# Optimization experiments

Measured on AMD Instinct MI355X. Metric: run time of the kernel, lower is better.

The kernel has to match this reference:

```python
"""Two layers of a hybrid decoder trunk with four parallel token mixers merged by
Griffin-style per-channel sigmoid gates, each layer followed by a SwiGLU FFN.

Per layer (pre-RMSNorm residual block):
  h  = RMSNorm(x)
  z  = h @ W_in   (single combined projection, columns partitioned among all
                   head groups of all mixers plus the four branch gates)
  A: DSA-style sparse attention (lightning indexer -> top-k key gather, QK-norm, NoPE)
  B: multi-scale causal pooling mixer (PoolFormer style, windows 2/4/8/16)
  C: chunked causal spatial-gating MLP (gMLP style, chunks of 128)
  D: stick-breaking attention (strictly causal, log-space cumulative sums)
  each branch -> D_MODEL via its own projection, merged as sum_n sigmoid(g_n) * y_n,
  then one output projection; x = x + merged
  x = x + SwiGLU(RMSNorm(x))

Input x: (BATCH, SEQ, D_MODEL) float32.  Output: (BATCH, SEQ, D_MODEL).
"""
import jax, jax.numpy as jnp
from jax import lax
import numpy as np

D_MODEL = 1024
BATCH = 4
SEQ = 4096
DEPTH = 2

N_BRANCH = 4
MIX_WIDTH = D_MODEL // N_BRANCH
EPS = 1e-6
Q_BLOCK = 128

A_HEAD_DIM = 64
A_HEADS = MIX_WIDTH // A_HEAD_DIM
IDX_HEADS = 8
IDX_DIM = 32
TOPK_MAX = 256

POOL_WINDOWS = (2, 4, 8, 16)
POOL_GROUPS = len(POOL_WINDOWS)
POOL_GROUP_DIM = MIX_WIDTH // POOL_GROUPS

GMLP_CHUNK = 128
GMLP_GROUPS = 4
GMLP_GROUP_DIM = MIX_WIDTH // GMLP_GROUPS

SB_HEAD_DIM = 64
SB_HEADS = MIX_WIDTH // SB_HEAD_DIM

D_FF = ((8 * D_MODEL + 3 * 256 - 1) // (3 * 256)) * 256

SPLIT_SIZES = (
    MIX_WIDTH, MIX_WIDTH, MIX_WIDTH,
    IDX_HEADS * IDX_DIM,
    IDX_DIM,
    IDX_HEADS,
    MIX_WIDTH,
    MIX_WIDTH, MIX_WIDTH,
    MIX_WIDTH, MIX_WIDTH, MIX_WIDTH,
    N_BRANCH * D_MODEL,
)
D_IN = sum(SPLIT_SIZES)


def _split_points():
    return [int(c) for c in np.cumsum(np.array(SPLIT_SIZES))[:-1]]


def rms_norm(x, g):
    xf = x.astype(jnp.float32)
    y = xf * lax.rsqrt(jnp.mean(xf * xf, axis=-1, keepdims=True) + EPS)
    return (y * g.astype(jnp.float32)).astype(x.dtype)


def layer_norm(x, g):
    xf = x.astype(jnp.float32)
    mu = jnp.mean(xf, axis=-1, keepdims=True)
    xc = xf - mu
    y = xc * lax.rsqrt(jnp.mean(xc * xc, axis=-1, keepdims=True) + EPS)
    return (y * g.astype(jnp.float32)).astype(x.dtype)


def sparse_indexed_attention(q, k, v, q_idx, k_idx, w_idx, q_norm, k_norm):
    """q,k,v: (B,S,H,Dh); q_idx: (B,S,HI,DI); k_idx: (B,S,DI); w_idx: (B,S,HI).
    Indexer I[t,s] = sum_h w[t,h] relu(q_idx[t,h].k_idx[s]) over causal s<=t;
    each query keeps the top-k keys (k = min(256, L/4)) and attends over the gathered keys."""
    B, S, H, Dh = q.shape
    topk = min(TOPK_MAX, S // 4)
    q = rms_norm(q, q_norm)
    k = rms_norm(k, k_norm)
    scale = Dh ** -0.5
    n_blocks = S // Q_BLOCK
    s_pos = jnp.arange(S)
    k_idx_f = k_idx.astype(jnp.float32)

    def block(i):
        start = i * Q_BLOCK
        qb = lax.dynamic_slice_in_dim(q, start, Q_BLOCK, axis=1)
        qib = lax.dynamic_slice_in_dim(q_idx, start, Q_BLOCK, axis=1).astype(jnp.float32)
        wb = lax.dynamic_slice_in_dim(w_idx, start, Q_BLOCK, axis=1).astype(jnp.float32)
        t_pos = start + jnp.arange(Q_BLOCK)
        head_scores = jax.nn.relu(jnp.einsum('bthd,bsd->bths', qib, k_idx_f))
        idx_score = jnp.einsum('bth,bths->bts', wb, head_scores)
        causal = s_pos[None, :] <= t_pos[:, None]
        idx_score = jnp.where(causal[None], idx_score, -jnp.inf)
        _, sel = lax.top_k(idx_score, topk)
        valid = sel <= t_pos[None, :, None]
        k_sel = jax.vmap(lambda kk, ii: kk[ii])(k, sel)
        v_sel = jax.vmap(lambda vv, ii: vv[ii])(v, sel)
        logits = jnp.einsum('bthd,btkhd->bhtk', qb, k_sel).astype(jnp.float32) * scale
        logits = jnp.where(valid[:, None], logits, -jnp.inf)
        p = jax.nn.softmax(logits, axis=-1).astype(v.dtype)
        return jnp.einsum('bhtk,btkhd->bthd', p, v_sel)

    out = lax.map(block, jnp.arange(n_blocks))
    return out.transpose(1, 0, 2, 3, 4).reshape(B, S, H * Dh)


def multiscale_pool(p, w_grp, scale):
    """p: (B,S,MIX_WIDTH). Group g: causal trailing mean over POOL_WINDOWS[g]
    positions (clipped at the sequence start) minus the token, per-group linear map,
    per-channel scale."""
    B, S, _ = p.shape
    pg = p.reshape(B, S, POOL_GROUPS, POOL_GROUP_DIM).astype(jnp.float32)
    csum = jnp.pad(jnp.cumsum(pg, axis=1), ((0, 0), (1, 0), (0, 0), (0, 0)))
    pos = jnp.arange(S)
    means = []
    for g, w in enumerate(POOL_WINDOWS):
        lo_idx = jnp.maximum(pos + 1 - w, 0)
        cnt = jnp.minimum(pos + 1, w).astype(jnp.float32)
        means.append((csum[:, 1:, g] - csum[:, lo_idx, g]) / cnt[None, :, None])
    pooled = jnp.stack(means, axis=2) - pg
    y = jnp.einsum('bsgc,gcd->bsgd', pooled, w_grp.astype(jnp.float32))
    return (y.reshape(B, S, MIX_WIDTH) * scale.astype(jnp.float32)).astype(p.dtype)


def chunked_spatial_gating(u, v, ln_g, w_s, b_s):
    """u, v: (B,S,MIX_WIDTH). Within chunks of GMLP_CHUNK positions:
    u * (tril(W_s[g]) @ LN(v)_g + b_g) per head group g."""
    B, S, _ = v.shape
    v = layer_norm(v, ln_g)
    vg = v.reshape(B, S // GMLP_CHUNK, GMLP_CHUNK, GMLP_GROUPS, GMLP_GROUP_DIM)
    mask = jnp.tril(jnp.ones((GMLP_CHUNK, GMLP_CHUNK), dtype=w_s.dtype))
    mixed = jnp.einsum('gts,bnsgd->bntgd', w_s * mask[None], vg)
    mixed = mixed + b_s.T[None, None, :, :, None]
    return u * mixed.reshape(B, S, MIX_WIDTH)


def stick_breaking_attention(q, k, v):
    """q,k,v: (B,S,H,Dh). A[t,s] = beta_ts * prod_{s<j<t}(1 - beta_tj), s < t,
    beta = sigmoid(q.k / sqrt(Dh)), computed in log space with reverse cumulative sums."""
    B, S, H, Dh = q.shape
    scale = Dh ** -0.5
    n_blocks = S // Q_BLOCK
    s_pos = jnp.arange(S)

    def block(i):
        start = i * Q_BLOCK
        qb = lax.dynamic_slice_in_dim(q, start, Q_BLOCK, axis=1)
        t_pos = start + jnp.arange(Q_BLOCK)
        z = jnp.einsum('bthd,bshd->bhts', qb, k).astype(jnp.float32) * scale
        strict = (s_pos[None, :] < t_pos[:, None])[None, None]
        log_1m = jnp.where(strict, jax.nn.log_sigmoid(-z), 0.0)
        tail = lax.cumsum(log_1m, axis=3, reverse=True) - log_1m
        a = jnp.where(strict, jnp.exp(jax.nn.log_sigmoid(z) + tail), 0.0)
        return jnp.einsum('bhts,bshd->bthd', a.astype(v.dtype), v)

    out = lax.map(block, jnp.arange(n_blocks))
    return out.transpose(1, 0, 2, 3, 4).reshape(B, S, H * Dh)


def hybrid_mixer(h, w_in, q_norm, k_norm, pool_w, pool_scale,
                 gm_norm, gm_ws, gm_b, w_branch, w_out):
    B, S, _ = h.shape
    z = h @ w_in
    (aq, ak, av, iq, ik, iw, pin, gu, gv, sq, sk, sv, gl) = jnp.split(z, _split_points(), axis=-1)
    o_a = sparse_indexed_attention(
        aq.reshape(B, S, A_HEADS, A_HEAD_DIM), ak.reshape(B, S, A_HEADS, A_HEAD_DIM),
        av.reshape(B, S, A_HEADS, A_HEAD_DIM), iq.reshape(B, S, IDX_HEADS, IDX_DIM),
        ik, iw, q_norm, k_norm)
    o_b = multiscale_pool(pin, pool_w, pool_scale)
    o_c = chunked_spatial_gating(jax.nn.gelu(gu), jax.nn.gelu(gv), gm_norm, gm_ws, gm_b)
    o_d = stick_breaking_attention(
        sq.reshape(B, S, SB_HEADS, SB_HEAD_DIM), sk.reshape(B, S, SB_HEADS, SB_HEAD_DIM),
        sv.reshape(B, S, SB_HEADS, SB_HEAD_DIM))
    o = jnp.stack([o_a, o_b, o_c, o_d], axis=2)
    proj = jnp.einsum('bsnw,nwd->bsnd', o, w_branch)
    gate = jax.nn.sigmoid(gl.astype(jnp.float32)).reshape(B, S, N_BRANCH, D_MODEL)
    merged = jnp.sum(gate.astype(proj.dtype) * proj, axis=2)
    return merged @ w_out


def swiglu_ffn(h, w_gate, w_up, w_down):
    return (jax.nn.silu(h @ w_gate) * (h @ w_up)) @ w_down


def setup_inputs(seed: int = 0) -> dict:
    key = jax.random.key(seed)
    ks = jax.random.split(key, 17)
    f32 = jnp.float32

    def nrm(k, shape, s):
        return jax.random.normal(k, shape, f32) * s

    return {
        "x": nrm(ks[0], (BATCH, SEQ, D_MODEL), 1.0),
        "mix_norm": 1.0 + nrm(ks[1], (DEPTH, D_MODEL), 0.05),
        "w_in": nrm(ks[2], (DEPTH, D_MODEL, D_IN), D_MODEL ** -0.5),
        "attn_q_norm": 1.0 + nrm(ks[3], (DEPTH, A_HEAD_DIM), 0.05),
        "attn_k_norm": 1.0 + nrm(ks[4], (DEPTH, A_HEAD_DIM), 0.05),
        "pool_w": nrm(ks[5], (DEPTH, POOL_GROUPS, POOL_GROUP_DIM, POOL_GROUP_DIM), POOL_GROUP_DIM ** -0.5),
        "pool_scale": 1.0 + nrm(ks[6], (DEPTH, MIX_WIDTH), 0.05),
        "gmlp_norm": 1.0 + nrm(ks[7], (DEPTH, MIX_WIDTH), 0.05),
        "gmlp_w_s": nrm(ks[8], (DEPTH, GMLP_GROUPS, GMLP_CHUNK, GMLP_CHUNK), GMLP_CHUNK ** -0.5),
        "gmlp_b": 1.0 + nrm(ks[9], (DEPTH, GMLP_GROUPS, GMLP_CHUNK), 0.1),
        "w_branch": nrm(ks[10], (DEPTH, N_BRANCH, MIX_WIDTH, D_MODEL), MIX_WIDTH ** -0.5),
        "w_out": nrm(ks[11], (DEPTH, D_MODEL, D_MODEL), D_MODEL ** -0.5),
        "ffn_norm": 1.0 + nrm(ks[12], (DEPTH, D_MODEL), 0.05),
        "w_ffn_gate": nrm(ks[13], (DEPTH, D_MODEL, D_FF), D_MODEL ** -0.5),
        "w_ffn_up": nrm(ks[14], (DEPTH, D_MODEL, D_FF), D_MODEL ** -0.5),
        "w_ffn_down": nrm(ks[15], (DEPTH, D_FF, D_MODEL), D_FF ** -0.5),
    }


def reference(x, mix_norm, w_in, attn_q_norm, attn_k_norm, pool_w, pool_scale,
              gmlp_norm, gmlp_w_s, gmlp_b, w_branch, w_out, ffn_norm,
              w_ffn_gate, w_ffn_up, w_ffn_down):
    for l in range(DEPTH):
        h = rms_norm(x, mix_norm[l])
        x = x + hybrid_mixer(h, w_in[l], attn_q_norm[l], attn_k_norm[l], pool_w[l],
                             pool_scale[l], gmlp_norm[l], gmlp_w_s[l], gmlp_b[l],
                             w_branch[l], w_out[l])
        h = rms_norm(x, ffn_norm[l])
        x = x + swiglu_ffn(h, w_ffn_gate[l], w_ffn_up[l], w_ffn_down[l])
    return x
```

## Files before the change

kernel.hip:

```cpp
#include <hip/hip_runtime.h>
#include <hip/hip_cooperative_groups.h>
#include <cstdio>
#include <cstdint>
namespace pg8 {
#define PG8_LAS __attribute__((address_space(3)))
typedef unsigned short bf16_t;
typedef short bf16x8 __attribute__((ext_vector_type(8)));
typedef float f32x4 __attribute__((ext_vector_type(4)));
typedef unsigned u32x4 __attribute__((ext_vector_type(4)));
constexpr int BM = 256, BK = 64, HALF = 128, HTB = HALF * BK * 2  , STAGE_BYTES = 8 * HTB, NXCD = 8, WGM = 8;

__host__ __device__ __forceinline__ int lds_byte(int r, int c) { const int st = (r >> 4) * 2 + (c >> 5), rr = r & 15, cc = c & 31, ob = rr * 64 + cc * 2; return st * 1024 + (ob ^ (((ob >> 9) & 1) << 5)); }
__host__ __device__ __forceinline__ void stage_rc(int b, int& R, int& C) { const int st = b / 1024, sb = b % 1024, swz = sb ^ (((sb >> 9) & 1) << 5); R = (st >> 1) * 16 + swz / 64; C = (st & 1) * 32 + (swz % 64) / 2; }
__host__ __device__ __forceinline__ int perm32(int rho) { const int n = rho >> 4, i = rho & 15; return 8 * (i >> 2) + 4 * n + (i & 3); }

struct Unit { int pm, pn; };
struct Gemm { const bf16_t* A; const bf16_t* Bt; int M, N, K; };

struct StaticOrder {
    int nM, nN, nwg, G, c;
    __host__ __device__ void init(int M, int N, int G_, int c_) { nM = M / BM; nN = N / BM; nwg = nM * nN; G = G_; c = c_; }
    __host__ __device__ bool next(int i, Unit& u) const {
        const long L = (long)i * G + c; if (L >= nwg) return false;
        int wgid = (int)L; { const int q = nwg / NXCD, r = nwg % NXCD, xcd = wgid % NXCD, off = wgid / NXCD; wgid = (xcd < r ? xcd * (q + 1) : r * (q + 1) + (xcd - r) * q) + off; }
        const int nig = WGM * nN, gid = wgid / nig, fm = gid * WGM, gsz = (nM - fm) < WGM ? (nM - fm) : WGM;
        u.pm = fm + ((wgid % nig) % gsz); u.pn = (wgid % nig) / gsz; return true;
    }
    __device__ __forceinline__ void a_ready(const Unit&) const {}
    __device__ __forceinline__ void done(const Unit&) const {}
};

__device__ __forceinline__ unsigned cvt_pk_bf16(float lo, float hi) { unsigned r; asm volatile("v_cvt_pk_bf16_f32 %0, %1, %2" : "=v"(r) : "v"(lo), "v"(hi)); return r; }
template <class Epi, class Sched, bool ALIGN_EPI = false, bool SP2 = false>
__device__ __forceinline__ void gemm_phase(PG8_LAS unsigned char* lds, const Gemm g, const Sched& S, const Epi& E) {
    int tid_ = threadIdx.x; asm volatile("" : "+v"(tid_)); const int tid = tid_, wid = __builtin_amdgcn_readfirstlane(tid >> 6), lane = tid & 63, wr = wid >> 2, wc = wid & 3, fr = lane & 15, fq = lane >> 4;
    const int K = g.K, nt = K / BK;
    unsigned voffA[2], voffB[2];
#pragma unroll
    for (int i = 0; i < 2; ++i) { int R, C; stage_rc(tid * 16 + i * 8192, R, C); const int Rb = Epi::PERM ? ((R & ~31) + perm32(R & 31)) : R;
        voffA[i] = (unsigned)(R * K + C) * 2u; voffB[i] = (unsigned)(Rb * K + C) * 2u; }
    const size_t kstep = (size_t)(BK * 2);
    const size_t hstep = (size_t)HALF * K * 2;
    const size_t tstep = 2 * hstep;
    const unsigned ldsw = (unsigned)wid * 1024u;
    const int aoff = lds_byte(wr * 64 + fr, fq * 8), boff = lds_byte(wc * 32 + fr, fq * 8);
#define PG8_SA(b, h) (((b) * 2 + (h)) * HTB)
#define PG8_SB(b, h) ((4 + (b) * 2 + (h)) * HTB)
#define PG8_STAGE(bufoff, gbase, voff) do { _Pragma("unroll") for (int _i = 0; _i < 2; ++_i) \
        __builtin_amdgcn_global_load_lds((const unsigned*)((const char*)(gbase) + (voff)[_i]), (PG8_LAS unsigned*)(lds + (bufoff) + ldsw + _i * 8192), 16, 0, 0); } while (0)
#define PG8_LDA(dst, b, h) do { _Pragma("unroll") for (int m = 0; m < 4; ++m) _Pragma("unroll") for (int k = 0; k < 2; ++k) dst[m][k] = *(const PG8_LAS bf16x8*)(lds + PG8_SA(b, h) + aoff + m * 2048 + k * 1024); } while (0)
#define PG8_LDB(dst, b, h) do { _Pragma("unroll") for (int n = 0; n < 2; ++n) _Pragma("unroll") for (int k = 0; k < 2; ++k) dst[n][k] = *(const PG8_LAS bf16x8*)(lds + PG8_SB(b, h) + boff + n * 2048 + k * 1024); } while (0)
#define PG8_MMA(ai, bj, At, Bt) do { __builtin_amdgcn_s_setprio(1); _Pragma("unroll") for (int m = 0; m < 4; ++m) _Pragma("unroll") for (int n = 0; n < 2; ++n) _Pragma("unroll") for (int k = 0; k < 2; ++k) \
        acc[ai][bj][m][n] = __builtin_amdgcn_mfma_f32_16x16x32_bf16(Bt[n][k], At[m][k], acc[ai][bj][m][n], 0, 0, 0); __builtin_amdgcn_s_setprio(0); } while (0)
#define PG8_WAIT_V(n) asm volatile("s_waitcnt vmcnt(" #n ")" ::: "memory")
#define PG8_WAIT_L(n) asm volatile("s_waitcnt lgkmcnt(" #n ")" ::: "memory")
#define PG8_BAR __builtin_amdgcn_s_barrier()
#define PG8_SCHED __builtin_amdgcn_sched_barrier(0)
    Unit cur, nxt; int ui = 0;
    if (!S.next(0, cur)) return;
    f32x4 acc[2][2][4][2];
#pragma unroll
    for (int a = 0; a < 2; ++a)
#pragma unroll
        for (int b = 0; b < 2; ++b)
#pragma unroll
            for (int m = 0; m < 4; ++m)
#pragma unroll
                for (int n = 0; n < 2; ++n) acc[a][b][m][n] = (f32x4){0.f, 0.f, 0.f, 0.f};
    bf16x8 At[4][2], B0[2][2], B1[2][2];
    const char* cA = (const char*)g.A + (size_t)cur.pm * tstep; const char* cB = (const char*)g.Bt + (size_t)cur.pn * tstep;
    S.a_ready(cur);
    if constexpr (SP2) {
        PG8_STAGE(PG8_SB(0, 0), cB, voffB); PG8_STAGE(PG8_SB(0, 1), cB + hstep, voffB); PG8_STAGE(PG8_SA(0, 0), cA, voffA); PG8_STAGE(PG8_SA(0, 1), cA + hstep, voffA);
        if (wr == 1) PG8_BAR;
        PG8_WAIT_V(2); PG8_BAR;
        PG8_STAGE(PG8_SB(1, 0), cB + kstep, voffB); PG8_STAGE(PG8_SA(1, 0), cA + kstep, voffA); PG8_STAGE(PG8_SB(1, 1), cB + hstep + kstep, voffB);
        PG8_WAIT_V(6); PG8_BAR;
    } else {
        PG8_STAGE(PG8_SB(0, 0), cB, voffB); PG8_STAGE(PG8_SA(0, 0), cA, voffA); PG8_STAGE(PG8_SB(0, 1), cB + hstep, voffB); PG8_STAGE(PG8_SA(0, 1), cA + hstep, voffA);
        if (wr == 1) PG8_BAR;
        PG8_WAIT_V(4); PG8_BAR;
        PG8_STAGE(PG8_SB(1, 0), cB + kstep, voffB); PG8_STAGE(PG8_SA(1, 0), cA + kstep, voffA); PG8_STAGE(PG8_SB(1, 1), cB + hstep + kstep, voffB);
        PG8_WAIT_V(6); PG8_BAR;
    }
    for (;;) {
        const bool has_next = S.next(ui + 1, nxt);
        const char* nA = has_next ? (const char*)g.A + (size_t)nxt.pm * tstep : cA; const char* nB = has_next ? (const char*)g.Bt + (size_t)nxt.pn * tstep : cB;
        for (int t = 0; t < nt; t += 2) {
            if constexpr (Epi::HOOK) { if (t != 0 && (t & 3) == 0) E.hook(acc, cur, (t >> 2) - 1, wr, wc, fr, fq); }
            const bool last = (t == nt - 2);
            const char* a1 = cA + (size_t)(t + 1) * kstep;
            const char* a2 = last ? nA : cA + (size_t)(t + 2) * kstep; const char* b2 = last ? nB : cB + (size_t)(t + 2) * kstep;
            const char* a3 = a2 + kstep; const char* b3 = b2 + kstep;
            if (last && has_next) S.a_ready(nxt);
            if constexpr (SP2) {
            PG8_LDB(B0, 0, 0); PG8_LDB(B1, 0, 1); PG8_SCHED; PG8_LDA(At, 0, 0); PG8_STAGE(PG8_SA(1, 1), a1 + hstep, voffA);
            PG8_WAIT_V(8); PG8_WAIT_L(0); PG8_BAR; PG8_MMA(0, 0, At, B0); PG8_MMA(0, 1, At, B1); PG8_BAR; PG8_SCHED;
            PG8_LDA(At, 0, 1); PG8_STAGE(PG8_SB(0, 0), b2, voffB); PG8_STAGE(PG8_SB(0, 1), b2 + hstep, voffB); PG8_STAGE(PG8_SA(0, 0), a2, voffA);
            PG8_WAIT_V(8); PG8_WAIT_L(0); PG8_BAR; PG8_MMA(1, 0, At, B0); PG8_MMA(1, 1, At, B1); PG8_BAR; PG8_SCHED;
            PG8_LDB(B0, 1, 0); PG8_LDB(B1, 1, 1); PG8_SCHED; PG8_LDA(At, 1, 0); PG8_STAGE(PG8_SA(0, 1), a2 + hstep, voffA);
            PG8_WAIT_V(8); PG8_WAIT_L(0); PG8_BAR; PG8_MMA(0, 0, At, B0); PG8_MMA(0, 1, At, B1); PG8_BAR; PG8_SCHED;
            PG8_LDA(At, 1, 1); PG8_STAGE(PG8_SB(1, 0), b3, voffB); PG8_STAGE(PG8_SB(1, 1), b3 + hstep, voffB); PG8_STAGE(PG8_SA(1, 0), a3, voffA);
            PG8_WAIT_V(8); PG8_WAIT_L(0); PG8_BAR; PG8_MMA(1, 0, At, B0); PG8_MMA(1, 1, At, B1); PG8_BAR; PG8_SCHED;
            } else {
            PG8_LDB(B0, 0, 0); PG8_SCHED; PG8_LDA(At, 0, 0); PG8_STAGE(PG8_SA(1, 1), a1 + hstep, voffA);
            PG8_WAIT_L(8); PG8_BAR; PG8_WAIT_L(0); PG8_MMA(0, 0, At, B0); PG8_BAR; PG8_SCHED;
            PG8_LDB(B1, 0, 1); PG8_STAGE(PG8_SB(0, 0), b2, voffB);
            PG8_BAR; PG8_WAIT_L(0); PG8_MMA(0, 1, At, B1); PG8_BAR;
            PG8_LDA(At, 0, 1); PG8_STAGE(PG8_SA(0, 0), a2, voffA);
            PG8_BAR; PG8_WAIT_L(0); PG8_MMA(1, 0, At, B0); PG8_BAR; PG8_SCHED;
            PG8_STAGE(PG8_SB(0, 1), b2 + hstep, voffB);
            PG8_WAIT_V(6); PG8_BAR; PG8_MMA(1, 1, At, B1); PG8_BAR;
            PG8_LDB(B0, 1, 0); PG8_SCHED; PG8_LDA(At, 1, 0); PG8_STAGE(PG8_SA(0, 1), a2 + hstep, voffA);
            PG8_WAIT_L(8); PG8_BAR; PG8_WAIT_L(0); PG8_MMA(0, 0, At, B0); PG8_BAR; PG8_SCHED;
            PG8_LDB(B1, 1, 1); PG8_STAGE(PG8_SB(1, 0), b3, voffB);
            PG8_BAR; PG8_WAIT_L(0); PG8_MMA(0, 1, At, B1); PG8_BAR;
            PG8_LDA(At, 1, 1); PG8_STAGE(PG8_SA(1, 0), a3, voffA);
            PG8_BAR; PG8_WAIT_L(0); PG8_MMA(1, 0, At, B0); PG8_BAR; PG8_SCHED;
            PG8_STAGE(PG8_SB(1, 1), b3 + hstep, voffB);
            PG8_WAIT_V(6); PG8_BAR; PG8_MMA(1, 1, At, B1); PG8_BAR;
            }
        }
        if constexpr (ALIGN_EPI) { if (wr == 0) PG8_BAR; }
        if constexpr (!Epi::AFTER_DRAIN) { E(acc, cur, wr, wc, fr, fq); S.done(cur); }
        if (!has_next) break;
#pragma unroll
        for (int a = 0; a < 2; ++a)
#pragma unroll
            for (int b = 0; b < 2; ++b)
#pragma unroll
                for (int m = 0; m < 4; ++m)
#pragma unroll
                    for (int n = 0; n < 2; ++n) acc[a][b][m][n] = (f32x4){0.f, 0.f, 0.f, 0.f};
        cur = nxt; cA = nA; cB = nB; ++ui;
        if constexpr (ALIGN_EPI) { if (wr == 1) PG8_BAR; }
    }
    PG8_WAIT_V(0);
    if constexpr (!ALIGN_EPI) { if (wr == 0) PG8_BAR; }
    PG8_BAR;
    if constexpr (Epi::AFTER_DRAIN) { E.fused(acc, cur, wr, wc, fr, fq, lds, wid, lane); S.done(cur); }
#undef PG8_SA
#undef PG8_SB
#undef PG8_STAGE
#undef PG8_LDA
#undef PG8_LDB
#undef PG8_MMA
#undef PG8_WAIT_V
#undef PG8_WAIT_L
#undef PG8_BAR
#undef PG8_SCHED
}
}
namespace cg = cooperative_groups;
using pg8::bf16_t; using pg8::bf16x8; using pg8::f32x4; using pg8::u32x4; using pg8::Unit; using pg8::cvt_pk_bf16;
typedef unsigned u32x2 __attribute__((ext_vector_type(2)));
#define LAS __attribute__((address_space(3)))
#define LDS_WAIT() asm volatile("s_waitcnt lgkmcnt(0)" ::: "memory")

constexpr int M_ = 16384, DM = 1024, SEQ = 4096, DFF = 2816, DIN = 6696, NINP = 6912;
constexpr float EPSN = 1e-6f;
constexpr float LOG2E = 1.4426950408889634f, LN2 = 0.6931471805599453f;
constexpr float C2 = 0.125f * LOG2E;

constexpr size_t MiB = (size_t)1 << 20;
constexpr size_t WS_WIN = 1 * MiB;
constexpr size_t WS_WB = WS_WIN + (size_t)NINP * 1024 * 2;
constexpr size_t WS_WOUT = WS_WB + 2 * MiB;
constexpr size_t WS_WGU = WS_WOUT + 2 * MiB;
constexpr size_t WS_WD = WS_WGU + 11 * MiB;
constexpr size_t WS_WP = WS_WD + (size_t)1024 * 2816 * 2;
constexpr size_t WS_WS = WS_WP + 32768;
static_assert(WS_WS + 131072 <= 36 * MiB, "weights region");
constexpr size_t WS_XN = 36 * MiB;
constexpr size_t WS_R1 = 68 * MiB;
constexpr size_t WS_G = WS_R1, WS_KA = WS_R1 + 64 * MiB, WS_VTA = WS_KA + 8 * MiB, WS_IQ = WS_VTA + 8 * MiB;
constexpr size_t WS_S = 156 * MiB;
constexpr size_t WS_PIN = WS_S, WS_GU = WS_S + 8 * MiB, WS_GV = WS_S + 16 * MiB, WS_SQ = WS_S + 24 * MiB, WS_SK = WS_S + 32 * MiB,
                 WS_VTS = WS_S + 40 * MiB, WS_QA = WS_S + 48 * MiB, WS_MASK = WS_S + 56 * MiB, WS_IK = 220 * MiB, WS_IW = 221 * MiB, WS_OCAT = 222 * MiB  , WS_END = 254 * MiB;

__device__ __forceinline__ float bf2f(unsigned short v) { return __uint_as_float((unsigned)v << 16); }
__device__ __forceinline__ float bflo(unsigned v) { return __uint_as_float(v << 16); }
__device__ __forceinline__ float bfhi(unsigned v) { return __uint_as_float(v & 0xffff0000u); }
__device__ __forceinline__ unsigned short f2bf(float f) { return (unsigned short)(cvt_pk_bf16(f, 0.f) & 0xffffu); }
__device__ __forceinline__ float sigmoidf_(float x) { return __builtin_amdgcn_rcpf(1.f + __builtin_amdgcn_exp2f(-x * LOG2E)); }
__device__ __forceinline__ float gelu_tanh(float x) { const float u = 0.7978845608028654f * (x + 0.044715f * x * x * x); return x * __builtin_amdgcn_rcpf(1.f + __builtin_amdgcn_exp2f(-2.f * LOG2E * u)); }
__device__ __forceinline__ f32x4 mfma16(bf16x8 a, bf16x8 b, f32x4 c) { return __builtin_amdgcn_mfma_f32_16x16x32_bf16(a, b, c, 0, 0, 0); }
__device__ __forceinline__ bf16x8 mk8(unsigned a, unsigned b, unsigned c, unsigned d) { u32x4 v = {a, b, c, d}; return __builtin_bit_cast(bf16x8, v); }

struct EpiIn {
    static constexpr bool PERM = true, AFTER_DRAIN = false, HOOK = false;
    unsigned char* ws; const float *qn, *kn;
    __device__ __forceinline__ void operator()(const f32x4 (&acc)[2][2][4][2], const Unit& u, int wr, int wc, int fr, int fq) const {
        bf16_t* const QA = (bf16_t*)(ws + WS_QA); bf16_t* const KA = (bf16_t*)(ws + WS_KA); bf16_t* const VTA = (bf16_t*)(ws + WS_VTA); bf16_t* const IQ = (bf16_t*)(ws + WS_IQ);
        bf16_t* const PIN = (bf16_t*)(ws + WS_PIN); bf16_t* const GU = (bf16_t*)(ws + WS_GU); bf16_t* const GV = (bf16_t*)(ws + WS_GV); bf16_t* const SQ = (bf16_t*)(ws + WS_SQ);
        bf16_t* const SK = (bf16_t*)(ws + WS_SK); bf16_t* const VTS = (bf16_t*)(ws + WS_VTS); bf16_t* const IK = (bf16_t*)(ws + WS_IK); float* const IW = (float*)(ws + WS_IW); unsigned char* const G = ws + WS_G;
        const int pn = u.pn; const int row0 = u.pm * 256 + wr * 64 + fr; const int cl = wc * 32 + 8 * fq;
        if (pn >= 11) {
            unsigned char* gp = G + (size_t)row0 * 4096 + (pn - 11) * 256 + cl;
#pragma unroll
            for (int ai = 0; ai < 2; ++ai)
#pragma unroll
                for (int m = 0; m < 4; ++m)
#pragma unroll
                    for (int bj = 0; bj < 2; ++bj) {
                        unsigned w2[2];
#pragma unroll
                        for (int n = 0; n < 2; ++n) { const f32x4 v = acc[ai][bj][m][n]; unsigned pk = 0;
#pragma unroll
                            for (int i = 0; i < 4; ++i) { const unsigned qv = (unsigned)(sigmoidf_(v[i]) * 255.f + 0.5f); pk |= qv << (8 * i); }
                            w2[n] = pk; }
                        *(u32x2*)(gp + (size_t)(ai * 128 + m * 16) * 4096 + bj * 128) = (u32x2){w2[0], w2[1]};
                    }
            return;
        }
        if (pn <= 1) {
            const float* gw = pn == 0 ? qn : kn; const float sc = pn == 0 ? C2 : 1.f; bf16_t* T = pn == 0 ? QA : KA;
            f32x4 gv[2][2];
#pragma unroll
            for (int bj = 0; bj < 2; ++bj)
#pragma unroll
                for (int n = 0; n < 2; ++n) gv[bj][n] = *(const f32x4*)(gw + bj * 32 + 8 * fq + 4 * n);
#pragma unroll
            for (int ai = 0; ai < 2; ++ai)
#pragma unroll
                for (int m = 0; m < 4; ++m) {
                    float ss = 0.f;
#pragma unroll
                    for (int bj = 0; bj < 2; ++bj)
#pragma unroll
                        for (int n = 0; n < 2; ++n) { const f32x4 v = acc[ai][bj][m][n]; ss += (v[0] * v[0] + v[1] * v[1]) + (v[2] * v[2] + v[3] * v[3]); }
                    ss += __shfl_xor(ss, 16); ss += __shfl_xor(ss, 32);
                    const float rinv = __builtin_amdgcn_rsqf(ss * (1.f / 64.f) + EPSN) * sc;
                    bf16_t* rp = T + (size_t)(row0 + ai * 128 + m * 16) * 256 + wc * 64 + 8 * fq;
#pragma unroll
                    for (int bj = 0; bj < 2; ++bj) { const f32x4 v0 = acc[ai][bj][m][0] * gv[bj][0] * rinv, v1 = acc[ai][bj][m][1] * gv[bj][1] * rinv;
                        u32x4 w; w.x = cvt_pk_bf16(v0[0], v0[1]); w.y = cvt_pk_bf16(v0[2], v0[3]); w.z = cvt_pk_bf16(v1[0], v1[1]); w.w = cvt_pk_bf16(v1[2], v1[3]);
                        *(u32x4*)(rp + bj * 32) = w; }
                }
            return;
        }
        if (pn == 2 || pn == 9) {
            bf16_t* T = pn == 2 ? VTA : VTS;
#pragma unroll
            for (int ai = 0; ai < 2; ++ai)
#pragma unroll
                for (int m = 0; m < 4; ++m) { const int row = row0 + ai * 128 + m * 16; const int b = row >> 12, t = row & 4095;
#pragma unroll
                    for (int bj = 0; bj < 2; ++bj)
#pragma unroll
                        for (int n = 0; n < 2; ++n) { const f32x4 v = acc[ai][bj][m][n];
#pragma unroll
                            for (int i = 0; i < 4; ++i) T[((size_t)b * 256 + bj * 128 + cl + 4 * n + i) * 4096 + t] = f2bf(v[i]); }
                }
            return;
        }
        if (pn == 10) {
            if (wc == 0) {
#pragma unroll
                for (int ai = 0; ai < 2; ++ai)
#pragma unroll
                    for (int m = 0; m < 4; ++m) { const f32x4 v0 = acc[ai][0][m][0], v1 = acc[ai][0][m][1];
                        u32x4 w; w.x = cvt_pk_bf16(v0[0], v0[1]); w.y = cvt_pk_bf16(v0[2], v0[3]); w.z = cvt_pk_bf16(v1[0], v1[1]); w.w = cvt_pk_bf16(v1[2], v1[3]);
                        *(u32x4*)(IK + (size_t)(row0 + ai * 128 + m * 16) * 32 + 8 * fq) = w; }
            } else if (wc == 1 && fq == 0) {
#pragma unroll
                for (int ai = 0; ai < 2; ++ai)
#pragma unroll
                    for (int m = 0; m < 4; ++m) { float* p = IW + (size_t)(row0 + ai * 128 + m * 16) * 8; *(f32x4*)p = acc[ai][0][m][0]; *(f32x4*)(p + 4) = acc[ai][0][m][1]; }
            }
            return;
        }
        {
            bf16_t* T = pn == 3 ? IQ : pn == 4 ? PIN : pn == 5 ? GU : pn == 6 ? GV : pn == 7 ? SQ : SK;
            const bool act = (pn == 5 || pn == 6); const float sc = pn == 7 ? 0.125f : 1.f;
#pragma unroll
            for (int ai = 0; ai < 2; ++ai)
#pragma unroll
                for (int m = 0; m < 4; ++m) { bf16_t* rp = T + (size_t)(row0 + ai * 128 + m * 16) * 256 + cl;
#pragma unroll
                    for (int bj = 0; bj < 2; ++bj) { f32x4 v0 = acc[ai][bj][m][0] * sc, v1 = acc[ai][bj][m][1] * sc;
                        if (act) {
#pragma unroll
                            for (int i = 0; i < 4; ++i) { v0[i] = gelu_tanh(v0[i]); v1[i] = gelu_tanh(v1[i]); } }
                        u32x4 w; w.x = cvt_pk_bf16(v0[0], v0[1]); w.y = cvt_pk_bf16(v0[2], v0[3]); w.z = cvt_pk_bf16(v1[0], v1[1]); w.w = cvt_pk_bf16(v1[2], v1[3]);
                        *(u32x4*)(rp + bj * 128) = w; }
                }
        }
    }
};

struct EpiMerge {
    static constexpr bool PERM = true, AFTER_DRAIN = false, HOOK = true;
    const unsigned char* G; bf16_t* MG;
    __device__ __forceinline__ void hook(f32x4 (&acc)[2][2][4][2], const Unit& u, int s, int wr, int wc, int fr, int fq) const {
        const int row0 = u.pm * 256 + wr * 64 + fr; const int col0 = u.pn * 256 + wc * 32 + 8 * fq;
        const unsigned char* gp0 = G + (size_t)row0 * 4096 + s * 1024 + col0;
#pragma unroll
        for (int ai = 0; ai < 2; ++ai)
#pragma unroll
            for (int m = 0; m < 4; ++m) {
#pragma unroll
                for (int bj = 0; bj < 2; ++bj) { const unsigned char* gp = gp0 + (size_t)(ai * 128 + m * 16) * 4096 + bj * 128;
                    const u32x2 ga = *(const u32x2*)gp, gb = *(const u32x2*)(gp + 1024);
#pragma unroll
                    for (int i = 0; i < 4; ++i) {
                        const float a0 = fmaxf((float)((ga.x >> (8 * i)) & 255u), 1.f), b0 = fmaxf((float)((gb.x >> (8 * i)) & 255u), 1.f);
                        const float a1 = fmaxf((float)((ga.y >> (8 * i)) & 255u), 1.f), b1 = fmaxf((float)((gb.y >> (8 * i)) & 255u), 1.f);
                        acc[ai][bj][m][0][i] *= a0 * __builtin_amdgcn_rcpf(b0); acc[ai][bj][m][1][i] *= a1 * __builtin_amdgcn_rcpf(b1); }
                }
                asm volatile("" ::: "memory"); }
    }
    __device__ __forceinline__ void operator()(const f32x4 (&acc)[2][2][4][2], const Unit& u, int wr, int wc, int fr, int fq) const {
        const int row0 = u.pm * 256 + wr * 64 + fr; const int col0 = u.pn * 256 + wc * 32 + 8 * fq;
        const unsigned char* gp0 = G + (size_t)row0 * 4096 + 3 * 1024 + col0; bf16_t* mp0 = MG + (size_t)row0 * 1024 + col0;
#pragma unroll
        for (int ai = 0; ai < 2; ++ai)
#pragma unroll
            for (int m = 0; m < 4; ++m) {
#pragma unroll
                for (int bj = 0; bj < 2; ++bj) { const size_t ro = (size_t)(ai * 128 + m * 16);
                    const u32x2 gb = *(const u32x2*)(gp0 + ro * 4096 + bj * 128);
                    f32x4 v0 = acc[ai][bj][m][0], v1 = acc[ai][bj][m][1];
#pragma unroll
                    for (int i = 0; i < 4; ++i) { v0[i] *= fmaxf((float)((gb.x >> (8 * i)) & 255u), 1.f) * (1.f / 255.f); v1[i] *= fmaxf((float)((gb.y >> (8 * i)) & 255u), 1.f) * (1.f / 255.f); }
                    u32x4 w; w.x = cvt_pk_bf16(v0[0], v0[1]); w.y = cvt_pk_bf16(v0[2], v0[3]); w.z = cvt_pk_bf16(v1[0], v1[1]); w.w = cvt_pk_bf16(v1[2], v1[3]);
                    *(u32x4*)(mp0 + ro * 1024 + bj * 128) = w; }
                asm volatile("" ::: "memory"); }
    }
};

struct EpiResid {
    static constexpr bool PERM = true, AFTER_DRAIN = false, HOOK = false;
    const float* base; float* out;
    __device__ __forceinline__ void operator()(const f32x4 (&acc)[2][2][4][2], const Unit& u, int wr, int wc, int fr, int fq) const {
        const int row0 = u.pm * 256 + wr * 64 + fr; const int col0 = u.pn * 256 + wc * 32 + 8 * fq;
#pragma unroll
        for (int ai = 0; ai < 2; ++ai)
#pragma unroll
            for (int m = 0; m < 4; ++m) { const size_t off = (size_t)(row0 + ai * 128 + m * 16) * 1024 + col0;
#pragma unroll
                for (int bj = 0; bj < 2; ++bj) { const f32x4 b0 = *(const f32x4*)(base + off + bj * 128), b1 = *(const f32x4*)(base + off + bj * 128 + 4);
                    *(f32x4*)(out + off + bj * 128) = b0 + acc[ai][bj][m][0]; *(f32x4*)(out + off + bj * 128 + 4) = b1 + acc[ai][bj][m][1]; }
                asm volatile("" ::: "memory"); }
    }
};

struct EpiSwiGLU {
    static constexpr bool PERM = true, AFTER_DRAIN = false, HOOK = false;
    bf16_t* ACT;
    __device__ __forceinline__ void operator()(const f32x4 (&acc)[2][2][4][2], const Unit& u, int wr, int wc, int fr, int fq) const {
        const int row0 = u.pm * 256 + wr * 64 + fr; const int f0 = u.pn * 128 + wc * 32 + 8 * fq;
#pragma unroll
        for (int ai = 0; ai < 2; ++ai)
#pragma unroll
            for (int m = 0; m < 4; ++m) { f32x4 r[2];
#pragma unroll
                for (int n = 0; n < 2; ++n) { const f32x4 g = acc[ai][0][m][n], up = acc[ai][1][m][n];
#pragma unroll
                    for (int i = 0; i < 4; ++i) r[n][i] = g[i] * sigmoidf_(g[i]) * up[i]; }
                u32x4 w; w.x = cvt_pk_bf16(r[0][0], r[0][1]); w.y = cvt_pk_bf16(r[0][2], r[0][3]); w.z = cvt_pk_bf16(r[1][0], r[1][1]); w.w = cvt_pk_bf16(r[1][2], r[1][3]);
                *(u32x4*)(ACT + (size_t)(row0 + ai * 128 + m * 16) * DFF + f0) = w; }
    }
};

__device__ __forceinline__ void cvt_item(const float* src, int ld, int col0, int nvalid, int K, bf16_t* WT, int dst_row0, int kb, LAS float* scr, int lane) {
    const int k0 = 64 * kb, c = lane & 31;
#pragma unroll 8
    for (int i = 0; i < 32; ++i) { const int kk = 2 * i + (lane >> 5); float v = 0.f; if (c < nvalid) v = src[(size_t)(k0 + kk) * ld + col0 + c]; scr[kk * 33 + c] = v; }
    LDS_WAIT();
    const int c8 = lane & 7;
#pragma unroll
    for (int j = 0; j < 4; ++j) { const int n = (lane >> 3) + 8 * j; const LAS float* s = scr + (8 * c8) * 33 + n;
        u32x4 o; o.x = cvt_pk_bf16(s[0 * 33], s[1 * 33]); o.y = cvt_pk_bf16(s[2 * 33], s[3 * 33]); o.z = cvt_pk_bf16(s[4 * 33], s[5 * 33]); o.w = cvt_pk_bf16(s[6 * 33], s[7 * 33]);
        *(u32x4*)(WT + (size_t)(dst_row0 + n) * K + k0 + 8 * c8) = o; }
    LDS_WAIT();
}
__device__ __forceinline__ float wave_sum(float v) {
#pragma unroll
    for (int o = 1; o < 64; o <<= 1) v += __shfl_xor(v, o);
    return v;
}
__device__ __forceinline__ float wave_max(float v) {
#pragma unroll
    for (int o = 1; o < 64; o <<= 1) v = fmaxf(v, __shfl_xor(v, o));
    return v;
}
__device__ __forceinline__ void rmsnorm_rows(const float* xs, const float* gamma, bf16_t* XN, int gw, int ngw, int lane) {
    f32x4 gm[4];
#pragma unroll
    for (int j = 0; j < 4; ++j) gm[j] = *(const f32x4*)(gamma + 4 * lane + 256 * j);
    for (int m = gw; m < M_; m += ngw) {
        const f32x4* xr = (const f32x4*)(xs + (size_t)m * DM) + lane; f32x4 v[4]; float s = 0.f;
#pragma unroll
        for (int j = 0; j < 4; ++j) { v[j] = xr[64 * j]; s += (v[j].x * v[j].x + v[j].y * v[j].y) + (v[j].z * v[j].z + v[j].w * v[j].w); }
        const float r = __builtin_amdgcn_rsqf(wave_sum(s) * (1.f / DM) + EPSN);
        u32x2* o8 = (u32x2*)(XN + (size_t)m * DM) + lane;
#pragma unroll
        for (int j = 0; j < 4; ++j) { const f32x4 y = v[j] * r * gm[j]; o8[64 * j] = (u32x2){cvt_pk_bf16(y.x, y.y), cvt_pk_bf16(y.z, y.w)}; }
    }
}

struct Ptrs {
    const float *w_in, *qn, *kn, *pool_w, *pool_scale, *gm_norm, *gm_ws, *gm_b, *w_branch, *w_out, *w_gate, *w_up, *w_down;
};

__device__ __forceinline__ void convert_weights(const Ptrs& P, unsigned char* ws, LAS float* scr, int gw, int ngw, int lane, int gtid, int ngt) {
    bf16_t* WinT = (bf16_t*)(ws + WS_WIN); bf16_t* WbT = (bf16_t*)(ws + WS_WB); bf16_t* WoutT = (bf16_t*)(ws + WS_WOUT); bf16_t* WguT = (bf16_t*)(ws + WS_WGU);
    bf16_t* WdT = (bf16_t*)(ws + WS_WD); bf16_t* WpT = (bf16_t*)(ws + WS_WP); bf16_t* Wtril = (bf16_t*)(ws + WS_WS);
    constexpr int I_A = 216 * 16, I_B = 512, I_C = 512, I_D = 176 * 16, I_E = 32 * 44, I_F = 8, NIT = I_A + I_B + I_C + I_D + I_E + I_F;
    for (int it = gw; it < NIT; it += ngw) {
        int r = it;
        if (r < I_A) { const int rb = r >> 4, kb = r & 15, tile = rb >> 3, sub = rb & 7; int col0, nv = 32;
            if (tile <= 1) col0 = tile * 256 + (sub & 3) * 64 + (sub >> 2) * 32;
            else if (tile == 2) col0 = 512 + sub * 32;
            else if (tile == 3) col0 = 768 + sub * 32;
            else if (tile <= 9) col0 = 1064 + (tile - 4) * 256 + sub * 32;
            else if (tile == 10) { col0 = sub == 0 ? 1024 : 1056; nv = sub == 0 ? 32 : (sub == 1 ? 8 : 0); }
            else col0 = 2600 + (tile - 11) * 256 + sub * 32;
            cvt_item(P.w_in, DIN, col0, nv, 1024, WinT, rb * 32, kb, scr, lane); continue; }
        r -= I_A;
        if (r < I_B) { const int rb = r >> 4, kb = r & 15; cvt_item(P.w_branch, 1024, rb * 32, 32, 1024, WbT, rb * 32, kb, scr, lane); continue; }
        r -= I_B;
        if (r < I_C) { const int rb = r >> 4, kb = r & 15; cvt_item(P.w_out, 1024, rb * 32, 32, 1024, WoutT, rb * 32, kb, scr, lane); continue; }
        r -= I_C;
        if (r < I_D) { const int rb = r >> 4, kb = r & 15, tile = rb >> 3, sub = rb & 7;
            cvt_item((sub >> 2) ? P.w_up : P.w_gate, DFF, tile * 128 + (sub & 3) * 32, 32, 1024, WguT, rb * 32, kb, scr, lane); continue; }
        r -= I_D;
        if (r < I_E) { const int rb = r / 44, kb = r % 44; cvt_item(P.w_down, 1024, rb * 32, 32, DFF, WdT, rb * 32, kb, scr, lane); continue; }
        r -= I_E;
        { const int gp = r >> 1, rb = r & 1; cvt_item(P.pool_w + gp * 4096, 64, rb * 32, 32, 64, WpT + gp * 4096, rb * 32, 0, scr, lane); }
    }
    for (int e = gtid; e < 4 * 128 * 128; e += ngt) { const int s = e & 127, t = (e >> 7) & 127; Wtril[e] = (s <= t) ? f2bf(P.gm_ws[e]) : (unsigned short)0; }
}

__device__ __forceinline__ unsigned mono_key(float s) { const unsigned b = __float_as_uint(s); return b ^ ((unsigned)((int)b >> 31) | 0x80000000u); }

#define wr_lane(dst, sval, ln) asm volatile("s_nop 4\n\tv_writelane_b32 %0, %1, %2\n\ts_nop 1" : "+v"(dst) : "s"(sval), "n"(ln))
template <int NBLK> __device__ __forceinline__ unsigned a1_bisect(const unsigned (&v)[64]) {
    unsigned prefix = 0u;
#pragma unroll 1
    for (int bit = 31; bit >= 0; --bit) {
        const unsigned cand = prefix | (1u << bit);
        int cnt = 0;
#pragma unroll
        for (int blk = 0; blk < NBLK; ++blk) {
            unsigned long long bl[8];
#pragma unroll
            for (int k = 0; k < 8; ++k) bl[k] = __ballot(v[blk * 8 + k] >= cand);
            __builtin_amdgcn_sched_barrier(0);
#pragma unroll
            for (int k = 0; k < 8; ++k) cnt += __builtin_popcountll(bl[k]);
            __builtin_amdgcn_sched_barrier(0);
        }
        if (cnt >= 256) { prefix = cand; if (cnt == 256) break; }
    }
    return prefix;
}
constexpr int A1_ROWF = 4100;
__device__ __forceinline__ void phase_a1(unsigned char* lds, const bf16_t* IQ, const bf16_t* IK, const float* IW, unsigned short* MASK, int tid, int bid, int G) {
    const int lane = tid & 63, w = __builtin_amdgcn_readfirstlane(tid >> 6), q = lane & 15, g = lane >> 4;
    unsigned* keys = (unsigned*)lds;
#ifndef REP_A1X
#define REP_A1X 1
#endif
    for (int L2 = bid; L2 < 1024 * REP_A1X; L2 += G) {
        const int L = L2 & 1023;
        const int b = L >> 8, c = L & 255, qg = (b & 1) ? 255 - c : c;
        const int row0 = b * SEQ + qg * 16;
        const int nreg = (qg >> 2) + 1;
        if (qg <= 15) {
#pragma unroll
            for (int half = 0; half < 2; ++half) { const int qq = half * 8 + w; const int t = qg * 16 + qq; unsigned mlo = 0u, mhi = 0u;
#pragma unroll
                for (int r = 0; r < 4; ++r) { const unsigned long long bal = __ballot(64 * r + lane <= t);
                    wr_lane(mlo, (unsigned)bal, r); wr_lane(mhi, (unsigned)(bal >> 32), r); }
                if (lane < nreg) *(u32x2*)(MASK + (size_t)(row0 + qq) * 256 + 4 * lane) = (u32x2){mlo, mhi}; }
            continue;
        }
        unsigned u[128];
        {
            bf16x8 iqf[8]; float wv[8];
#pragma unroll
            for (int h = 0; h < 8; ++h) iqf[h] = *(const bf16x8*)(IQ + (size_t)(row0 + q) * 256 + h * 32 + 8 * g);
            { const f32x4 a = *(const f32x4*)(IW + (size_t)(row0 + q) * 8), bq = *(const f32x4*)(IW + (size_t)(row0 + q) * 8 + 4);
              wv[0] = a[0]; wv[1] = a[1]; wv[2] = a[2]; wv[3] = a[3]; wv[4] = bq[0]; wv[5] = bq[1]; wv[6] = bq[2]; wv[7] = bq[3]; }
#ifndef REP_SC
#define REP_SC 1
#endif
#pragma unroll 1
            for (int rs_ = 0; rs_ < REP_SC; ++rs_)
#pragma unroll
            for (int blk = 0; blk < 8; ++blk) {
                if (32 * blk + w <= qg) {
                    bf16x8 kf[4];
#pragma unroll
                    for (int ii = 0; ii < 4; ++ii) { const int kt = 8 * (4 * blk + ii) + w; kf[ii] = *(const bf16x8*)(IK + (size_t)(b * SEQ + kt * 16 + q) * 32 + 8 * g); }
#pragma unroll
                    for (int ii = 0; ii < 4; ++ii) { const int i = 4 * blk + ii; const int kt = 8 * i + w;
                        f32x4 s = {0.f, 0.f, 0.f, 0.f};
#pragma unroll
                        for (int h = 0; h < 8; ++h) { const f32x4 a = mfma16(kf[ii], iqf[h], (f32x4){0.f, 0.f, 0.f, 0.f});
#pragma unroll
                            for (int j = 0; j < 4; ++j) s[j] = __builtin_fmaf(wv[h], fmaxf(a[j], 0.f), s[j]); }
#pragma unroll
                        for (int j = 0; j < 4; ++j) { unsigned uu = mono_key(s[j]); if (kt > qg || (kt == qg && (4 * g + j) > q)) uu = 0u; u[4 * i + j] = uu; }
                    }
                } else {
#pragma unroll
                    for (int r = 0; r < 16; ++r) u[16 * blk + r] = 0u;
                }
            }
        }
#pragma unroll 1
        for (int half = 0; half < 2; ++half) {
            if ((q >> 3) == half) {
                unsigned* krow = keys + (q & 7) * A1_ROWF + 4 * g;
#pragma unroll
                for (int i = 0; i < 32; ++i) { const int kt = 8 * i + w; if (kt <= qg) *(u32x4*)(krow + kt * 16) = (u32x4){u[4 * i], u[4 * i + 1], u[4 * i + 2], u[4 * i + 3]}; }
            }
            __syncthreads();
            {
                const int qq = half * 8 + w; const unsigned* krow = keys + w * A1_ROWF + lane; const int nkeys = (qg + 1) * 16;
                unsigned v[64];
#pragma unroll
                for (int blk = 0; blk < 8; ++blk) {
                    if (nreg > blk * 8) {
#pragma unroll
                        for (int r = blk * 8; r < blk * 8 + 8; ++r) { const unsigned x = krow[64 * r]; v[r] = (64 * r + lane < nkeys) ? x : 0u; }
                    } else {
#pragma unroll
                        for (int r = blk * 8; r < blk * 8 + 8; ++r) v[r] = 0u;
                    }
                }
                unsigned prefix;
                switch ((nreg + 7) >> 3) {
                    case 1: prefix = a1_bisect<1>(v); break; case 2: prefix = a1_bisect<2>(v); break; case 3: prefix = a1_bisect<3>(v); break; case 4: prefix = a1_bisect<4>(v); break;
                    case 5: prefix = a1_bisect<5>(v); break; case 6: prefix = a1_bisect<6>(v); break; case 7: prefix = a1_bisect<7>(v); break; default: prefix = a1_bisect<8>(v); break;
                }
                const unsigned thr = prefix > 1u ? prefix : 1u;
                unsigned mlo = 0u, mhi = 0u;
#pragma unroll
                for (int r = 0; r < 64; ++r) { const unsigned long long bal = __ballot(v[r] >= thr);
                    wr_lane(mlo, (unsigned)bal, r); wr_lane(mhi, (unsigned)(bal >> 32), r); }
                if (lane < nreg) *(u32x2*)(MASK + (size_t)(row0 + qq) * 256 + 4 * lane) = (u32x2){mlo, mhi};
            }
            __syncthreads();
        }
    }
}

__device__ __forceinline__ void phase_a2(unsigned char* lds, const bf16_t* QA, bf16_t* OA, const bf16_t* KA, const bf16_t* VTA, const unsigned short* MASK,
                                         const float* qn, const float* kn, int tid, int bid, int G) {
    const int lane = tid & 63, w = __builtin_amdgcn_readfirstlane(tid >> 6), q = lane & 15, g = lane >> 4;
    bf16_t* Kt = (bf16_t*)lds;
    bf16_t* Vt = (bf16_t*)(lds + 2 * 64 * 72 * 2);
    const float msh = LOG2E * 8.f * wave_max(fabsf(qn[lane])) * wave_max(fabsf(kn[lane])) * 1.02f + 0.25f;
    const int srow = tid >> 3, sch = tid & 7;
    for (int L = bid; L < 512; L += G) {
        const int jj = L >> 8, c = L & 255, bh = c >> 4, qb = jj ? 31 - (c & 15) : (c & 15);
        const int b = bh >> 2, h = bh & 3;
        const int qgw = qb * 8 + w;
        const int row0 = b * SEQ + qb * 128 + 16 * w;
        bf16x8 qf[2];
#pragma unroll
        for (int hf = 0; hf < 2; ++hf) qf[hf] = *(const bf16x8*)(QA + (size_t)(row0 + q) * 256 + h * 64 + hf * 32 + 8 * g);
        const unsigned short* mrow = MASK + (size_t)(row0 + q) * 256;
        const int nsteps = 2 * qb + 2;
        const bf16_t* ksrc = KA + (size_t)(b * SEQ + srow) * 256 + h * 64 + sch * 8;
        const bf16_t* vsrc = VTA + (size_t)(b * 256 + h * 64 + srow) * SEQ + sch * 8;
        u32x4 kreg = *(const u32x4*)ksrc, vreg = *(const u32x4*)vsrc;
        *(u32x4*)(Kt + srow * 72 + sch * 8) = kreg; *(u32x4*)(Vt + srow * 72 + sch * 8) = vreg;
        u32x2 mcur = *(const u32x2*)mrow, mnext = mcur;
        f32x4 o[4]; float lsum = 0.f;
#pragma unroll
        for (int d = 0; d < 4; ++d) o[d] = (f32x4){0.f, 0.f, 0.f, 0.f};
        __syncthreads();
        for (int st = 0; st < nsteps; ++st) {
            const int buf = st & 1; const bool more = st + 1 < nsteps;
            if (more) { kreg = *(const u32x4*)(ksrc + (size_t)(st + 1) * 64 * 256); vreg = *(const u32x4*)(vsrc + (st + 1) * 64); mnext = *(const u32x2*)(mrow + (st + 1) * 4); }
            const bf16_t* kb_ = Kt + buf * 64 * 72; const bf16_t* vb_ = Vt + buf * 64 * 72;
#pragma unroll
            for (int p = 0; p < 2; ++p) {
                const int kt0 = st * 4 + 2 * p;
                if (kt0 <= qgw) {
                    const unsigned mw = p ? mcur.y : mcur.x;
                    const unsigned nib0 = (mw >> (4 * g)) & 15u, nib1 = (kt0 + 1 <= qgw) ? ((mw >> (16 + 4 * g)) & 15u) : 0u;
                    const bf16_t* kr0 = kb_ + (p * 32 + q) * 72 + 8 * g; const bf16_t* kr1 = kr0 + 16 * 72;
                    f32x4 a0 = mfma16(*(const bf16x8*)kr0, qf[0], (f32x4){0.f, 0.f, 0.f, 0.f}); a0 = mfma16(*(const bf16x8*)(kr0 + 32), qf[1], a0);
                    f32x4 a1 = mfma16(*(const bf16x8*)kr1, qf[0], (f32x4){0.f, 0.f, 0.f, 0.f}); a1 = mfma16(*(const bf16x8*)(kr1 + 32), qf[1], a1);
                    float p0[4], p1[4];
#pragma unroll
                    for (int j = 0; j < 4; ++j) { p0[j] = ((nib0 >> j) & 1u) ? __builtin_amdgcn_exp2f(a0[j] - msh) : 0.f; p1[j] = ((nib1 >> j) & 1u) ? __builtin_amdgcn_exp2f(a1[j] - msh) : 0.f; }
                    lsum += ((p0[0] + p0[1]) + (p0[2] + p0[3])) + ((p1[0] + p1[1]) + (p1[2] + p1[3]));
                    const bf16x8 pf = mk8(cvt_pk_bf16(p0[0], p0[1]), cvt_pk_bf16(p0[2], p0[3]), cvt_pk_bf16(p1[0], p1[1]), cvt_pk_bf16(p1[2], p1[3]));
#pragma unroll
                    for (int d = 0; d < 4; ++d) { const bf16_t* vr = vb_ + (d * 16 + q) * 72 + p * 32 + 4 * g;
                        const u32x2 lo = *(const u32x2*)vr, hi = *(const u32x2*)(vr + 16);
                        o[d] = mfma16(mk8(lo.x, lo.y, hi.x, hi.y), pf, o[d]); }
                }
            }
            if (more) { *(u32x4*)(Kt + (buf ^ 1) * 64 * 72 + srow * 72 + sch * 8) = kreg; *(u32x4*)(Vt + (buf ^ 1) * 64 * 72 + srow * 72 + sch * 8) = vreg; }
            __syncthreads();
            mcur = mnext;
        }
        lsum += __shfl_xor(lsum, 16); lsum += __shfl_xor(lsum, 32);
        const float inv = 1.f / lsum;
#pragma unroll
        for (int d = 0; d < 4; ++d) { const f32x4 v = o[d] * inv;
            *(u32x2*)(OA + (size_t)(row0 + q) * 1024 + h * 64 + d * 16 + 4 * g) = (u32x2){cvt_pk_bf16(v[0], v[1]), cvt_pk_bf16(v[2], v[3])}; }
    }
}

__device__ __forceinline__ void phase_b(const bf16_t* PIN, const bf16_t* WpT, const float* pscale, bf16_t* OB, int gw, int ngw, int lane) {
    const int q = lane & 15, g4 = lane >> 4;
    for (int L = gw; L < 4096; L += ngw) {
        const int gp = L >> 10, tg = L & 1023; const int row = tg * 16 + q; const int t = row & (SEQ - 1);
        const int win = 2 << gp; const int cnt = (t + 1 < win) ? t + 1 : win; const float inv = 1.f / (float)cnt;
        f32x4 acc[4];
#pragma unroll
        for (int d = 0; d < 4; ++d) acc[d] = (f32x4){0.f, 0.f, 0.f, 0.f};
#pragma unroll
        for (int ch = 0; ch < 2; ++ch) {
            const bf16_t* p = PIN + (size_t)row * 256 + gp * 64 + ch * 32 + 8 * g4;
            u32x4 wv[16];
#pragma unroll
            for (int i = 0; i < 16; ++i) { wv[i] = (u32x4){0u, 0u, 0u, 0u}; if (i < win && i <= t) wv[i] = *(const u32x4*)(p - (size_t)i * 256); }
            float own[8], sum[8];
            own[0] = bflo(wv[0].x); own[1] = bfhi(wv[0].x); own[2] = bflo(wv[0].y); own[3] = bfhi(wv[0].y); own[4] = bflo(wv[0].z); own[5] = bfhi(wv[0].z); own[6] = bflo(wv[0].w); own[7] = bfhi(wv[0].w);
#pragma unroll
            for (int k = 0; k < 8; ++k) sum[k] = own[k];
#pragma unroll
            for (int i = 1; i < 16; ++i) { const u32x4 v = wv[i];
                sum[0] += bflo(v.x); sum[1] += bfhi(v.x); sum[2] += bflo(v.y); sum[3] += bfhi(v.y); sum[4] += bflo(v.z); sum[5] += bfhi(v.z); sum[6] += bflo(v.w); sum[7] += bfhi(v.w); }
            float pl[8];
#pragma unroll
            for (int k = 0; k < 8; ++k) pl[k] = sum[k] * inv - own[k];
            const bf16x8 bfr = mk8(cvt_pk_bf16(pl[0], pl[1]), cvt_pk_bf16(pl[2], pl[3]), cvt_pk_bf16(pl[4], pl[5]), cvt_pk_bf16(pl[6], pl[7]));
#pragma unroll
            for (int d = 0; d < 4; ++d) { const bf16x8 afr = *(const bf16x8*)(WpT + gp * 4096 + (d * 16 + q) * 64 + ch * 32 + 8 * g4); acc[d] = mfma16(afr, bfr, acc[d]); }
        }
#pragma unroll
        for (int d = 0; d < 4; ++d) { const int d0 = d * 16 + 4 * g4; const f32x4 sc = *(const f32x4*)(pscale + gp * 64 + d0); const f32x4 v = acc[d] * sc;
            *(u32x2*)(OB + (size_t)row * 1024 + gp * 64 + d0) = (u32x2){cvt_pk_bf16(v[0], v[1]), cvt_pk_bf16(v[2], v[3])}; }
    }
}

__device__ __forceinline__ void phase_c(unsigned char* lds, const bf16_t* GV, const bf16_t* GU, bf16_t* OC, const float* gamma, const bf16_t* Wtril, const float* gbias, int tid, int bid, int G) {
    bf16_t* LT = (bf16_t*)lds;
    const int lane = tid & 63, w = __builtin_amdgcn_readfirstlane(tid >> 6), q = lane & 15, g4 = lane >> 4;
    for (int L = bid; L < 512; L += G) {
        const int gp = L & 3, chk = L >> 2; const int R0 = chk * 128;
        {
            const int row = tid >> 2, part = tid & 3;
            const bf16_t* src = GV + (size_t)(R0 + row) * 256 + part * 64;
            float x[64];
#pragma unroll
            for (int k8 = 0; k8 < 8; ++k8) { const u32x4 v = *(const u32x4*)(src + 8 * k8);
                x[8 * k8 + 0] = bflo(v.x); x[8 * k8 + 1] = bfhi(v.x); x[8 * k8 + 2] = bflo(v.y); x[8 * k8 + 3] = bfhi(v.y); x[8 * k8 + 4] = bflo(v.z); x[8 * k8 + 5] = bfhi(v.z); x[8 * k8 + 6] = bflo(v.w); x[8 * k8 + 7] = bfhi(v.w); }
            float s = 0.f;
#pragma unroll
            for (int k = 0; k < 64; ++k) s += x[k];
            s += __shfl_xor(s, 1); s += __shfl_xor(s, 2);
            const float mean = s * (1.f / 256.f); float ss = 0.f;
#pragma unroll
            for (int k = 0; k < 64; ++k) { const float dd = x[k] - mean; ss += dd * dd; }
            ss += __shfl_xor(ss, 1); ss += __shfl_xor(ss, 2);
            const float rstd = __builtin_amdgcn_rsqf(ss * (1.f / 256.f) + EPSN);
            if (part == gp) {
#pragma unroll
                for (int k4 = 0; k4 < 16; ++k4) { const f32x4 gm = *(const f32x4*)(gamma + gp * 64 + 4 * k4);
#pragma unroll
                    for (int i = 0; i < 4; ++i) LT[(4 * k4 + i) * 136 + row] = f2bf((x[4 * k4 + i] - mean) * rstd * gm[i]); }
            }
        }
        __syncthreads();
        {
            f32x4 acc[4];
#pragma unroll
            for (int d = 0; d < 4; ++d) acc[d] = (f32x4){0.f, 0.f, 0.f, 0.f};
            const int t = 16 * w + q; const int nsb = ((16 * w + 15) >> 5) + 1;
            for (int sb = 0; sb < nsb; ++sb) {
                const bf16x8 bfr = *(const bf16x8*)(Wtril + ((size_t)gp * 128 + t) * 128 + sb * 32 + 8 * g4);
#pragma unroll
                for (int d = 0; d < 4; ++d) { const bf16x8 afr = *(const bf16x8*)(LT + (d * 16 + q) * 136 + sb * 32 + 8 * g4); acc[d] = mfma16(afr, bfr, acc[d]); }
            }
            const float bias = gbias[gp * 128 + t];
#pragma unroll
            for (int d = 0; d < 4; ++d) { const size_t eo = (size_t)(R0 + t) * 256 + gp * 64 + d * 16 + 4 * g4; const u32x2 uu = *(const u32x2*)(GU + eo);
                const float r0 = bflo(uu.x) * (acc[d][0] + bias), r1 = bfhi(uu.x) * (acc[d][1] + bias), r2 = bflo(uu.y) * (acc[d][2] + bias), r3 = bfhi(uu.y) * (acc[d][3] + bias);
                *(u32x2*)(OC + (size_t)(R0 + t) * 1024 + gp * 64 + d * 16 + 4 * g4) = (u32x2){cvt_pk_bf16(r0, r1), cvt_pk_bf16(r2, r3)}; }
        }
        __syncthreads();
    }
}

__device__ __forceinline__ void sb_tile(const f32x4 z, int kbase, int tq, int g, float& carry, float (&a)[4]) {
    float lm[4]; bool msk[4];
#pragma unroll
    for (int j = 0; j < 4; ++j) { msk[j] = (kbase + 4 * g + j) >= tq;
        const float e = __builtin_amdgcn_exp2f(-fabsf(z[j]) * LOG2E); const float sp = fmaxf(z[j], 0.f) + __builtin_amdgcn_logf(1.f + e) * LN2;
        lm[j] = msk[j] ? 0.f : -sp; }
    const float suf2 = lm[3], suf1 = lm[3] + lm[2], suf0 = suf1 + lm[1]; const float T = suf0 + lm[0];
    const float x16 = __shfl_xor(T, 16); const float Pp = T + x16; const float Qq = __shfl_xor(Pp, 32);
    const float Sg = ((g & 1) ? 0.f : x16) + ((g & 2) ? 0.f : Qq);
    const float base = carry + Sg;
    const float tl[4] = {base + suf0, base + suf1, base + suf2, base};
#pragma unroll
    for (int j = 0; j < 4; ++j) a[j] = msk[j] ? 0.f : __builtin_amdgcn_exp2f((z[j] + lm[j] + tl[j]) * LOG2E);
    carry += Pp + Qq;
}
__device__ __forceinline__ void phase_d(const bf16_t* SQ, bf16_t* OD, const bf16_t* SK, const bf16_t* VTS, int gw, int ngw, int lane) {
    const int q = lane & 15, g = lane >> 4;
    for (int L = gw; L < 4096; L += ngw) {
        const int qg = L & 255, bh = L >> 8, b = bh >> 2, h = bh & 3;
        const int row0 = b * SEQ + qg * 16; const int tq = qg * 16 + q;
        bf16x8 qf[2];
#pragma unroll
        for (int hf = 0; hf < 2; ++hf) qf[hf] = *(const bf16x8*)(SQ + (size_t)(row0 + q) * 256 + h * 64 + hf * 32 + 8 * g);
        f32x4 o[4];
#pragma unroll
        for (int d = 0; d < 4; ++d) o[d] = (f32x4){0.f, 0.f, 0.f, 0.f};
        float carry = 0.f;
        for (int pp = qg >> 1; pp >= 0; --pp) {
            const int kt0 = 2 * pp, kt1 = kt0 + 1;
            float a0[4], a1[4];
            if (kt1 <= qg) {
                const bf16_t* kr = SK + (size_t)(b * SEQ + kt1 * 16 + q) * 256 + h * 64 + 8 * g;
                f32x4 z = mfma16(*(const bf16x8*)kr, qf[0], (f32x4){0.f, 0.f, 0.f, 0.f}); z = mfma16(*(const bf16x8*)(kr + 32), qf[1], z);
                sb_tile(z, kt1 * 16, tq, g, carry, a1);
            } else {
#pragma unroll
                for (int j = 0; j < 4; ++j) a1[j] = 0.f;
            }
            {
                const bf16_t* kr = SK + (size_t)(b * SEQ + kt0 * 16 + q) * 256 + h * 64 + 8 * g;
                f32x4 z = mfma16(*(const bf16x8*)kr, qf[0], (f32x4){0.f, 0.f, 0.f, 0.f}); z = mfma16(*(const bf16x8*)(kr + 32), qf[1], z);
                sb_tile(z, kt0 * 16, tq, g, carry, a0);
            }
            const bf16x8 pf = mk8(cvt_pk_bf16(a0[0], a0[1]), cvt_pk_bf16(a0[2], a0[3]), cvt_pk_bf16(a1[0], a1[1]), cvt_pk_bf16(a1[2], a1[3]));
#pragma unroll
            for (int d = 0; d < 4; ++d) { const bf16_t* vr = VTS + (size_t)(b * 256 + h * 64 + d * 16 + q) * SEQ + kt0 * 16 + 4 * g;
                const u32x2 lo = *(const u32x2*)vr, hi = *(const u32x2*)(vr + 16);
                o[d] = mfma16(mk8(lo.x, lo.y, hi.x, hi.y), pf, o[d]); }
            if (__all(carry < -104.f)) break;
        }
#pragma unroll
        for (int d = 0; d < 4; ++d) *(u32x2*)(OD + (size_t)(row0 + q) * 1024 + h * 64 + d * 16 + 4 * g) = (u32x2){cvt_pk_bf16(o[d][0], o[d][1]), cvt_pk_bf16(o[d][2], o[d][3])};
    }
}

#define XB_TMO      128
#define XB_XCNT(j)  (256  + 64 * (j))
#define XB_XSUB(j)  (1280 + 64 * (j))
#define XB_XGEN(j)  (2304 + 64 * (j))
#define XB_TOP      3328
#define XB_TOPGEN   3392
#define XCD_BAR_WORDS 3456
#define XB_SPIN_CAP (1u << 18)

__device__ __forceinline__ unsigned xb_ld(unsigned* p)              { return __hip_atomic_load(p, __ATOMIC_RELAXED, __HIP_MEMORY_SCOPE_AGENT); }
__device__ __forceinline__ unsigned xb_add(unsigned* p, unsigned v) { return __hip_atomic_fetch_add(p, v, __ATOMIC_RELAXED, __HIP_MEMORY_SCOPE_AGENT); }
__device__ __forceinline__ unsigned xb_xcc_id() { return (unsigned)__builtin_amdgcn_s_getreg((3 << 11) | 20) & 0xFu; }
#define XB_SPIN(cond, bar) do { unsigned _sp = 0; while (cond) { __builtin_amdgcn_s_sleep(1); \
    if ((++_sp & 255u) == 0u) { if (xb_ld(&(bar)[XB_TMO])) break; if (_sp > XB_SPIN_CAP) { atomicAdd(&(bar)[XB_TMO], 1u); break; } } } } while (0)

struct XcdBarrier {
    unsigned* bar; unsigned x;
    volatile LAS unsigned* st;
};

__device__ __forceinline__ XcdBarrier xcd_barrier_post(unsigned* bar, volatile LAS unsigned* st) {
    XcdBarrier b; b.bar = bar; b.x = xb_xcc_id(); b.st = st;
    if (threadIdx.x == 0) (void)xb_add(&bar[XB_XCNT(b.x)], 1u);
    return b;
}
__device__ __forceinline__ void xcd_barrier_complete(unsigned* bar, unsigned x, unsigned& nloc, unsigned& nx) {
    const unsigned G = gridDim.x * gridDim.y * gridDim.z;
    unsigned sum, cnt, mine, sp = 0u;
    for (;;) {
        sum = 0u; cnt = 0u; mine = 0u;
#pragma unroll
        for (unsigned j = 0; j < 16; ++j) { const unsigned c = xb_ld(&bar[XB_XCNT(j)]); sum += c; cnt += (c > 0u) ? 1u : 0u; mine = (j == x) ? c : mine; }
        if (sum == G) break;
        __builtin_amdgcn_s_sleep(1);
        if ((++sp & 255u) == 0u) { if (xb_ld(&bar[XB_TMO])) break; if (sp > XB_SPIN_CAP) { atomicAdd(&bar[XB_TMO], 1u); break; } }
    }
    nloc = mine > 0u ? mine : 1u; nx = cnt > 0u ? cnt : 1u;
}

__device__ __forceinline__ void xcd_barrier(const XcdBarrier& b) {
    asm volatile("s_waitcnt vmcnt(0)" ::: "memory");
    __syncthreads();
    if (threadIdx.x == 0) {
        unsigned* bar = b.bar;
        __builtin_amdgcn_s_waitcnt(0);
        unsigned nloc = b.st[0], nx = b.st[1];
        if (nloc == 0u) { xcd_barrier_complete(bar, b.x, nloc, nx); b.st[0] = nloc; b.st[1] = nx; }
        const unsigned old = xb_add(&bar[XB_XSUB(b.x)], 1u);
        const unsigned gen = old / nloc;
        if (old + 1u == (gen + 1u) * nloc) {
            __builtin_amdgcn_fence(__ATOMIC_RELEASE, "agent");
            asm volatile("s_waitcnt vmcnt(0)" ::: "memory");
            const unsigned og = xb_add(&bar[XB_TOP], 1u);
            const unsigned tg = og / nx;
            if (og + 1u == (tg + 1u) * nx) xb_add(&bar[XB_TOPGEN], 1u);
            else XB_SPIN(xb_ld(&bar[XB_TOPGEN]) == tg, bar);
            __builtin_amdgcn_fence(__ATOMIC_ACQUIRE, "agent");
            xb_add(&bar[XB_XGEN(b.x)], 1u);
            asm volatile("s_waitcnt vmcnt(0)" ::: "memory");
        } else {
            XB_SPIN(xb_ld(&bar[XB_XGEN(b.x)]) == gen, bar);
            __builtin_amdgcn_fence(__ATOMIC_ACQUIRE, "agent");
            asm volatile("s_waitcnt vmcnt(0)" ::: "memory");
        }
    }
    __syncthreads();
}

#ifndef REP_P0
#define REP_P0 1
#endif
#ifndef REP_P1
#define REP_P1 1
#endif
#ifndef REP_A1
#define REP_A1 1
#endif
#ifndef REP_BCD
#define REP_BCD 1
#endif
#ifndef REP_A2
#define REP_A2 1
#endif
#ifndef REP_MG
#define REP_MG 1
#endif
#ifndef REP_UP
#define REP_UP 1
#endif
#ifndef REP_WO
#define REP_WO 1
#endif
#ifndef REP_N2
#define REP_N2 1
#endif
#ifndef REP_DN
#define REP_DN 1
#endif
#ifndef REP_B
#define REP_B 1
#endif
#ifndef REP_C
#define REP_C 1
#endif
#ifndef REP_D
#define REP_D 1
#endif
#ifndef REP_SYNC
#define REP_SYNC 1
#endif
#define GSYNC() do { _Pragma("unroll 1") for (int r_ = 0; r_ < REP_SYNC; ++r_) xcd_barrier(bar); } while (0)
#define REPEAT(n) _Pragma("unroll 1") for (int rep_ = 0; rep_ < (n); ++rep_)
struct Args { const float* in[16]; float* out; unsigned char* ws; };
constexpr int LDS_BYTES = 147456;
__device__ __forceinline__ unsigned char* opq(unsigned char* p) { asm volatile("" : "+s"(p)); return p; }
__device__ __forceinline__ int opq_tid() { int t = threadIdx.x; asm volatile("" : "+v"(t)); return t; }
#define WSB(T, off) ((T*)(ws + (off)))
constexpr int PTAB_OFF = 147456 - 512, BST_OFF = 147456 - 64;
__device__ __forceinline__ void* ldp(PG8_LAS unsigned char* ldsl, int i) {
    unsigned off = PTAB_OFF + 8 * i; asm volatile("" : "+v"(off));
    const unsigned long long v = *(volatile LAS unsigned long long*)(ldsl + off);
    const unsigned lo = __builtin_amdgcn_readfirstlane((unsigned)v), hi = __builtin_amdgcn_readfirstlane((unsigned)(v >> 32));
    return (void*)(((unsigned long long)hi << 32) | lo);
}

__global__ void __launch_bounds__(512, 2) fwd_kernel(Args a) {
    extern __shared__ __attribute__((aligned(16))) unsigned char lds[];
    cg::grid_group grid = cg::this_grid();
    PG8_LAS unsigned char* ldsl = (PG8_LAS unsigned char*)lds;
    if (a.ws == nullptr) grid.sync();
    if (threadIdx.x == 0) { ((volatile LAS unsigned*)(ldsl + BST_OFF))[0] = 0u; ((volatile LAS unsigned*)(ldsl + BST_OFF))[1] = 0u; }
    if (threadIdx.x == 0) { LAS unsigned long long* tb = (LAS unsigned long long*)(ldsl + PTAB_OFF);
#pragma unroll
        for (int i = 0; i < 16; ++i) tb[i] = (unsigned long long)a.in[i];
        tb[16] = (unsigned long long)a.out; tb[17] = (unsigned long long)a.ws; }
    __syncthreads();
    XcdBarrier bar = xcd_barrier_post((unsigned*)a.ws + 1024, (volatile LAS unsigned*)(ldsl + BST_OFF));
#define INP(i) ((const float*)ldp(ldsl, (i)))
#define OUTP ((float*)ldp(ldsl, 16))
#define WSP ((unsigned char*)ldp(ldsl, 17))

#define PHASE_VARS unsigned char* ws = WSP; int bid = blockIdx.x; asm volatile("" : "+s"(bid)); int G = gridDim.x; asm volatile("" : "+s"(G)); \
    const int tid = opq_tid(), lane = tid & 63, wave = __builtin_amdgcn_readfirstlane(tid >> 6); const int gw = bid * 8 + wave, ngw = G * 8; (void)ws; (void)lane; (void)gw; (void)ngw;
#pragma unroll 1
    for (int l = 0; l < 2; ++l) {
        REPEAT(REP_P0) {
            PHASE_VARS
#ifndef NO_CVT
            Ptrs P;
            P.w_in = INP(2) + (size_t)l * DM * DIN; P.qn = INP(3) + l * 64; P.kn = INP(4) + l * 64; P.pool_w = INP(5) + l * 4 * 64 * 64; P.pool_scale = INP(6) + l * 256;
            P.gm_norm = INP(7) + l * 256; P.gm_ws = INP(8) + l * 4 * 128 * 128; P.gm_b = INP(9) + l * 4 * 128; P.w_branch = INP(10) + (size_t)l * 4 * 256 * 1024;
            P.w_out = INP(11) + (size_t)l * 1024 * 1024; P.w_gate = INP(13) + (size_t)l * DM * DFF; P.w_up = INP(14) + (size_t)l * DM * DFF; P.w_down = INP(15) + (size_t)l * DFF * DM;
            convert_weights(P, ws, (LAS float*)(ldsl + wave * 8448), gw, ngw, lane, bid * 512 + tid, G * 512);
#endif
            rmsnorm_rows(l == 0 ? INP(0) : OUTP, INP(1) + l * DM, WSB(bf16_t, WS_XN), gw, ngw, lane);
        }
        GSYNC();
        REPEAT(REP_P1) {
            PHASE_VARS
            pg8::Gemm g{WSB(bf16_t, WS_XN), WSB(bf16_t, WS_WIN), M_, NINP, DM}; pg8::StaticOrder S; S.init(M_, NINP, G, bid);
            EpiIn E{ws, INP(3) + l * 64, INP(4) + l * 64};
#ifndef NO_G1
            pg8::gemm_phase<EpiIn, pg8::StaticOrder, true, true>(ldsl, g, S, E);
#endif
        }
        GSYNC();
        REPEAT(REP_A1) {
            PHASE_VARS
#ifndef NO_A1
            phase_a1(lds, WSB(bf16_t, WS_IQ), WSB(bf16_t, WS_IK), WSB(float, WS_IW), WSB(unsigned short, WS_MASK), tid, bid, G);
#endif
            __syncthreads();
        }
        REPEAT(REP_BCD) {
        REPEAT(REP_C) {
            PHASE_VARS
#ifndef NO_C
            phase_c(lds, WSB(bf16_t, WS_GV), WSB(bf16_t, WS_GU), WSB(bf16_t, WS_OCAT) + 512, INP(7) + l * 256, WSB(bf16_t, WS_WS), INP(9) + l * 4 * 128, tid, bid, G);
#endif
        }
        REPEAT(REP_B) {
            PHASE_VARS
#ifndef NO_B
            phase_b(WSB(bf16_t, WS_PIN), WSB(bf16_t, WS_WP), INP(6) + l * 256, WSB(bf16_t, WS_OCAT) + 256, gw, ngw, lane);
#endif
        }
        REPEAT(REP_D) {
            PHASE_VARS
#ifndef NO_D
            phase_d(WSB(bf16_t, WS_SQ), WSB(bf16_t, WS_OCAT) + 768, WSB(bf16_t, WS_SK), WSB(bf16_t, WS_VTS), gw, ngw, lane);
#endif
        }
        }
        GSYNC();
        REPEAT(REP_A2) {
            PHASE_VARS
#ifndef NO_A2
            phase_a2(lds, WSB(bf16_t, WS_QA), WSB(bf16_t, WS_OCAT), WSB(bf16_t, WS_KA), WSB(bf16_t, WS_VTA), WSB(unsigned short, WS_MASK), INP(3) + l * 64, INP(4) + l * 64, tid, bid, G);
#endif
        }
        GSYNC();
        REPEAT(REP_MG) {
            PHASE_VARS
            pg8::Gemm g{WSB(bf16_t, WS_OCAT), WSB(bf16_t, WS_WB), M_, DM, DM}; pg8::StaticOrder S; S.init(M_, DM, G, bid);
            EpiMerge E{ws + WS_G, WSB(bf16_t, WS_XN)};
#ifndef NO_G2
            pg8::gemm_phase<EpiMerge, pg8::StaticOrder, true, true>(ldsl, g, S, E);
#endif
        }
        GSYNC();
        REPEAT(REP_WO) {
            PHASE_VARS
            pg8::Gemm g{WSB(bf16_t, WS_XN), WSB(bf16_t, WS_WOUT), M_, DM, DM}; pg8::StaticOrder S; S.init(M_, DM, G, bid);
            EpiResid E{l == 0 ? INP(0) : OUTP, rep_ == REP_WO - 1 ? OUTP : WSB(float, WS_S)};
#ifndef NO_G3
            pg8::gemm_phase<EpiResid, pg8::StaticOrder, true, true>(ldsl, g, S, E);
#endif
        }
        GSYNC();
        REPEAT(REP_N2) {
            PHASE_VARS
            rmsnorm_rows(OUTP, INP(12) + l * DM, WSB(bf16_t, WS_XN), gw, ngw, lane);
        }
        GSYNC();
        REPEAT(REP_UP) {
            PHASE_VARS
            pg8::Gemm g{WSB(bf16_t, WS_XN), WSB(bf16_t, WS_WGU), M_, 2 * DFF, DM}; pg8::StaticOrder S; S.init(M_, 2 * DFF, G, bid);
            EpiSwiGLU E{WSB(bf16_t, WS_R1)};
#ifndef NO_G4
            pg8::gemm_phase<EpiSwiGLU, pg8::StaticOrder, true, true>(ldsl, g, S, E);
#endif
        }
        GSYNC();
        REPEAT(REP_DN) {
            PHASE_VARS
            pg8::Gemm g{WSB(bf16_t, WS_R1), WSB(bf16_t, WS_WD), M_, DM, DFF}; pg8::StaticOrder S; S.init(M_, DM, G, bid);
            float* o = OUTP; EpiResid E{o, rep_ == REP_DN - 1 ? o : WSB(float, WS_S)};
#ifndef NO_G3
            pg8::gemm_phase<EpiResid, pg8::StaticOrder, true, true>(ldsl, g, S, E);
#endif
        }
        if (l == 0) GSYNC();
    }
}

extern "C" void kernel_launch(void* const* d_in, const int* in_sizes, int n_in, void* d_out, int out_size, void* d_ws, size_t ws_size, hipStream_t stream) {
    static int grid_blocks = 0;
    if (grid_blocks == 0) {
        if (n_in != 16 || out_size != M_ * DM || ws_size < WS_END) { fprintf(stderr, "kernel_launch: unexpected shapes (n_in %d out %d ws %zu)\n", n_in, out_size, ws_size); grid_blocks = -1; return; }
        int dev = 0, cus = 0, per_cu = 0;
        hipGetDevice(&dev);
        hipDeviceGetAttribute(&cus, hipDeviceAttributeMultiprocessorCount, dev);
        hipFuncSetAttribute((const void*)fwd_kernel, hipFuncAttributeMaxDynamicSharedMemorySize, LDS_BYTES);
        if (hipOccupancyMaxActiveBlocksPerMultiprocessor(&per_cu, (const void*)fwd_kernel, 512, LDS_BYTES) != hipSuccess || per_cu < 1) per_cu = 1;
        (void)hipGetLastError();
        grid_blocks = cus;
    }
    if (grid_blocks < 0) return;
    Args a{};
    for (int i = 0; i < 16; ++i) a.in[i] = (const float*)d_in[i];
    a.out = (float*)d_out; a.ws = (unsigned char*)d_ws;
    if (hipMemsetAsync(d_ws, 0, 65536, stream) != hipSuccess) { fprintf(stderr, "kernel_launch: memset failed\n"); return; }
    void* args[] = {&a};
    hipError_t e = hipLaunchCooperativeKernel((const void*)fwd_kernel, dim3(grid_blocks), dim3(512), args, LDS_BYTES, stream);
    if (e != hipSuccess) fprintf(stderr, "cooperative launch failed: %s (grid %d)\n", hipGetErrorString(e), grid_blocks);
}
```

Baseline: 2.081 ms.

## Fold RMSNorm into GEMM weights and epilogues, drop standalone norm passes

The norm gains are folded into the converted W_in and gate/up weights. The per-row rsqrt is now applied in the GEMM epilogues, using sum-of-squares that the residual epilogues accumulate atomically while they also write a bf16 copy of x. This removes the separate rmsnorm grid-sync phases. It also changes the indexer top-k: scoring blocks widen to 8, causal masking of keys is dropped, and ties are broken explicitly. The sparse attention bias is folded into the MFMA initial accumulator. Risks include atomic float ordering nondeterminism, bf16 rounding of unnormalized x, and reliance on masked/zeroed keys behaving as before.

```diff
diff --git a/kernel.hip b/kernel.hip
--- a/kernel.hip
+++ b/kernel.hip
@@ -163,6 +163,7 @@
 constexpr float C2 = 0.125f * LOG2E;
 
 constexpr size_t MiB = (size_t)1 << 20;
+constexpr size_t WS_SS0 = 128 * 1024, WS_SS1 = 256 * 1024;
 constexpr size_t WS_WIN = 1 * MiB;
 constexpr size_t WS_WB = WS_WIN + (size_t)NINP * 1024 * 2;
 constexpr size_t WS_WOUT = WS_WB + 2 * MiB;
@@ -189,12 +190,17 @@
 
 struct EpiIn {
     static constexpr bool PERM = true, AFTER_DRAIN = false, HOOK = false;
-    unsigned char* ws; const float *qn, *kn;
+    unsigned char* ws; const float *qn, *kn; const float* SS;
     __device__ __forceinline__ void operator()(const f32x4 (&acc)[2][2][4][2], const Unit& u, int wr, int wc, int fr, int fq) const {
         bf16_t* const QA = (bf16_t*)(ws + WS_QA); bf16_t* const KA = (bf16_t*)(ws + WS_KA); bf16_t* const VTA = (bf16_t*)(ws + WS_VTA); bf16_t* const IQ = (bf16_t*)(ws + WS_IQ);
         bf16_t* const PIN = (bf16_t*)(ws + WS_PIN); bf16_t* const GU = (bf16_t*)(ws + WS_GU); bf16_t* const GV = (bf16_t*)(ws + WS_GV); bf16_t* const SQ = (bf16_t*)(ws + WS_SQ);
         bf16_t* const SK = (bf16_t*)(ws + WS_SK); bf16_t* const VTS = (bf16_t*)(ws + WS_VTS); bf16_t* const IK = (bf16_t*)(ws + WS_IK); float* const IW = (float*)(ws + WS_IW); unsigned char* const G = ws + WS_G;
         const int pn = u.pn; const int row0 = u.pm * 256 + wr * 64 + fr; const int cl = wc * 32 + 8 * fq;
+        float rr[2][4];
+#pragma unroll
+        for (int ai = 0; ai < 2; ++ai)
+#pragma unroll
+            for (int m = 0; m < 4; ++m) rr[ai][m] = __builtin_amdgcn_rsqf(SS[row0 + ai * 128 + m * 16] * (1.f / 1024.f) + EPSN);
         if (pn >= 11) {
             unsigned char* gp = G + (size_t)row0 * 4096 + (pn - 11) * 256 + cl;
 #pragma unroll
@@ -205,7 +211,7 @@
                     for (int bj = 0; bj < 2; ++bj) {
                         unsigned w2[2];
 #pragma unroll
-                        for (int n = 0; n < 2; ++n) { const f32x4 v = acc[ai][bj][m][n]; unsigned pk = 0;
+                        for (int n = 0; n < 2; ++n) { const f32x4 v = (acc[ai][bj][m][n] * rr[ai][m]); unsigned pk = 0;
 #pragma unroll
                             for (int i = 0; i < 4; ++i) { const unsigned qv = (unsigned)(sigmoidf_(v[i]) * 255.f + 0.5f); pk |= qv << (8 * i); }
                             w2[n] = pk; }
@@ -228,12 +234,12 @@
 #pragma unroll
                     for (int bj = 0; bj < 2; ++bj)
 #pragma unroll
-                        for (int n = 0; n < 2; ++n) { const f32x4 v = acc[ai][bj][m][n]; ss += (v[0] * v[0] + v[1] * v[1]) + (v[2] * v[2] + v[3] * v[3]); }
+                        for (int n = 0; n < 2; ++n) { const f32x4 v = (acc[ai][bj][m][n] * rr[ai][m]); ss += (v[0] * v[0] + v[1] * v[1]) + (v[2] * v[2] + v[3] * v[3]); }
                     ss += __shfl_xor(ss, 16); ss += __shfl_xor(ss, 32);
                     const float rinv = __builtin_amdgcn_rsqf(ss * (1.f / 64.f) + EPSN) * sc;
                     bf16_t* rp = T + (size_t)(row0 + ai * 128 + m * 16) * 256 + wc * 64 + 8 * fq;
 #pragma unroll
-                    for (int bj = 0; bj < 2; ++bj) { const f32x4 v0 = acc[ai][bj][m][0] * gv[bj][0] * rinv, v1 = acc[ai][bj][m][1] * gv[bj][1] * rinv;
+                    for (int bj = 0; bj < 2; ++bj) { const f32x4 v0 = (acc[ai][bj][m][0] * rr[ai][m]) * gv[bj][0] * rinv, v1 = (acc[ai][bj][m][1] * rr[ai][m]) * gv[bj][1] * rinv;
                         u32x4 w; w.x = cvt_pk_bf16(v0[0], v0[1]); w.y = cvt_pk_bf16(v0[2], v0[3]); w.z = cvt_pk_bf16(v1[0], v1[1]); w.w = cvt_pk_bf16(v1[2], v1[3]);
                         *(u32x4*)(rp + bj * 32) = w; }
                 }
@@ -248,7 +254,7 @@
 #pragma unroll
                     for (int bj = 0; bj < 2; ++bj)
 #pragma unroll
-                        for (int n = 0; n < 2; ++n) { const f32x4 v = acc[ai][bj][m][n];
+                        for (int n = 0; n < 2; ++n) { const f32x4 v = (acc[ai][bj][m][n] * rr[ai][m]);
 #pragma unroll
                             for (int i = 0; i < 4; ++i) T[((size_t)b * 256 + bj * 128 + cl + 4 * n + i) * 4096 + t] = f2bf(v[i]); }
                 }
@@ -259,14 +265,14 @@
 #pragma unroll
                 for (int ai = 0; ai < 2; ++ai)
 #pragma unroll
-                    for (int m = 0; m < 4; ++m) { const f32x4 v0 = acc[ai][0][m][0], v1 = acc[ai][0][m][1];
+                    for (int m = 0; m < 4; ++m) { const f32x4 v0 = (acc[ai][0][m][0] * rr[ai][m]), v1 = (acc[ai][0][m][1] * rr[ai][m]);
                         u32x4 w; w.x = cvt_pk_bf16(v0[0], v0[1]); w.y = cvt_pk_bf16(v0[2], v0[3]); w.z = cvt_pk_bf16(v1[0], v1[1]); w.w = cvt_pk_bf16(v1[2], v1[3]);
                         *(u32x4*)(IK + (size_t)(row0 + ai * 128 + m * 16) * 32 + 8 * fq) = w; }
             } else if (wc == 1 && fq == 0) {
 #pragma unroll
                 for (int ai = 0; ai < 2; ++ai)
 #pragma unroll
-                    for (int m = 0; m < 4; ++m) { float* p = IW + (size_t)(row0 + ai * 128 + m * 16) * 8; *(f32x4*)p = acc[ai][0][m][0]; *(f32x4*)(p + 4) = acc[ai][0][m][1]; }
+                    for (int m = 0; m < 4; ++m) { float* p = IW + (size_t)(row0 + ai * 128 + m * 16) * 8; *(f32x4*)p = (acc[ai][0][m][0] * rr[ai][m]); *(f32x4*)(p + 4) = (acc[ai][0][m][1] * rr[ai][m]); }
             }
             return;
         }
@@ -278,7 +284,7 @@
 #pragma unroll
                 for (int m = 0; m < 4; ++m) { bf16_t* rp = T + (size_t)(row0 + ai * 128 + m * 16) * 256 + cl;
 #pragma unroll
-                    for (int bj = 0; bj < 2; ++bj) { f32x4 v0 = acc[ai][bj][m][0] * sc, v1 = acc[ai][bj][m][1] * sc;
+                    for (int bj = 0; bj < 2; ++bj) { f32x4 v0 = (acc[ai][bj][m][0] * rr[ai][m]) * sc, v1 = (acc[ai][bj][m][1] * rr[ai][m]) * sc;
                         if (act) {
 #pragma unroll
                             for (int i = 0; i < 4; ++i) { v0[i] = gelu_tanh(v0[i]); v1[i] = gelu_tanh(v1[i]); } }
@@ -331,31 +337,36 @@
 
 struct EpiResid {
     static constexpr bool PERM = true, AFTER_DRAIN = false, HOOK = false;
-    const float* base; float* out;
+    const float* base; float* out; bf16_t* XB; float* SS; int stat;
     __device__ __forceinline__ void operator()(const f32x4 (&acc)[2][2][4][2], const Unit& u, int wr, int wc, int fr, int fq) const {
         const int row0 = u.pm * 256 + wr * 64 + fr; const int col0 = u.pn * 256 + wc * 32 + 8 * fq;
 #pragma unroll
         for (int ai = 0; ai < 2; ++ai)
 #pragma unroll
-            for (int m = 0; m < 4; ++m) { const size_t off = (size_t)(row0 + ai * 128 + m * 16) * 1024 + col0;
+            for (int m = 0; m < 4; ++m) { const int row = row0 + ai * 128 + m * 16; const size_t off = (size_t)row * 1024 + col0; float ssum = 0.f;
 #pragma unroll
                 for (int bj = 0; bj < 2; ++bj) { const f32x4 b0 = *(const f32x4*)(base + off + bj * 128), b1 = *(const f32x4*)(base + off + bj * 128 + 4);
-                    *(f32x4*)(out + off + bj * 128) = b0 + acc[ai][bj][m][0]; *(f32x4*)(out + off + bj * 128 + 4) = b1 + acc[ai][bj][m][1]; }
+                    const f32x4 o0 = b0 + acc[ai][bj][m][0], o1 = b1 + acc[ai][bj][m][1];
+                    *(f32x4*)(out + off + bj * 128) = o0; *(f32x4*)(out + off + bj * 128 + 4) = o1;
+                    if (stat) { u32x4 w; w.x = cvt_pk_bf16(o0[0], o0[1]); w.y = cvt_pk_bf16(o0[2], o0[3]); w.z = cvt_pk_bf16(o1[0], o1[1]); w.w = cvt_pk_bf16(o1[2], o1[3]);
+                        *(u32x4*)(XB + off + bj * 128) = w;
+                        ssum += ((o0[0] * o0[0] + o0[1] * o0[1]) + (o0[2] * o0[2] + o0[3] * o0[3])) + ((o1[0] * o1[0] + o1[1] * o1[1]) + (o1[2] * o1[2] + o1[3] * o1[3])); } }
+                if (stat) { ssum += __shfl_xor(ssum, 16); ssum += __shfl_xor(ssum, 32); if (fq == 0) atomicAdd(SS + row, ssum); }
                 asm volatile("" ::: "memory"); }
     }
 };
 
 struct EpiSwiGLU {
     static constexpr bool PERM = true, AFTER_DRAIN = false, HOOK = false;
-    bf16_t* ACT;
+    bf16_t* ACT; const float* SS;
     __device__ __forceinline__ void operator()(const f32x4 (&acc)[2][2][4][2], const Unit& u, int wr, int wc, int fr, int fq) const {
         const int row0 = u.pm * 256 + wr * 64 + fr; const int f0 = u.pn * 128 + wc * 32 + 8 * fq;
 #pragma unroll
         for (int ai = 0; ai < 2; ++ai)
 #pragma unroll
-            for (int m = 0; m < 4; ++m) { f32x4 r[2];
-#pragma unroll
-                for (int n = 0; n < 2; ++n) { const f32x4 g = acc[ai][0][m][n], up = acc[ai][1][m][n];
+            for (int m = 0; m < 4; ++m) { f32x4 r[2]; const float rs = __builtin_amdgcn_rsqf(SS[row0 + ai * 128 + m * 16] * (1.f / 1024.f) + EPSN);
+#pragma unroll
+                for (int n = 0; n < 2; ++n) { const f32x4 g = acc[ai][0][m][n] * rs, up = acc[ai][1][m][n] * rs;
 #pragma unroll
                     for (int i = 0; i < 4; ++i) r[n][i] = g[i] * sigmoidf_(g[i]) * up[i]; }
                 u32x4 w; w.x = cvt_pk_bf16(r[0][0], r[0][1]); w.y = cvt_pk_bf16(r[0][2], r[0][3]); w.z = cvt_pk_bf16(r[1][0], r[1][1]); w.w = cvt_pk_bf16(r[1][2], r[1][3]);
@@ -363,10 +374,10 @@
     }
 };
 
-__device__ __forceinline__ void cvt_item(const float* src, int ld, int col0, int nvalid, int K, bf16_t* WT, int dst_row0, int kb, LAS float* scr, int lane) {
+__device__ __forceinline__ void cvt_item(const float* src, int ld, int col0, int nvalid, int K, bf16_t* WT, int dst_row0, int kb, LAS float* scr, int lane, const float* rs = nullptr) {
     const int k0 = 64 * kb, c = lane & 31;
 #pragma unroll 8
-    for (int i = 0; i < 32; ++i) { const int kk = 2 * i + (lane >> 5); float v = 0.f; if (c < nvalid) v = src[(size_t)(k0 + kk) * ld + col0 + c]; scr[kk * 33 + c] = v; }
+    for (int i = 0; i < 32; ++i) { const int kk = 2 * i + (lane >> 5); float v = 0.f; if (c < nvalid) v = src[(size_t)(k0 + kk) * ld + col0 + c]; if (rs) v *= rs[k0 + kk]; scr[kk * 33 + c] = v; }
     LDS_WAIT();
     const int c8 = lane & 7;
 #pragma unroll
@@ -400,8 +411,20 @@
     }
 }
 
+__device__ __forceinline__ void x_to_bf16_ss(const float* xs, bf16_t* XN, float* SS, int gw, int ngw, int lane) {
+    for (int m = gw; m < M_; m += ngw) {
+        const f32x4* xr = (const f32x4*)(xs + (size_t)m * DM) + lane; f32x4 v[4]; float s = 0.f;
+#pragma unroll
+        for (int j = 0; j < 4; ++j) { v[j] = xr[64 * j]; s += (v[j].x * v[j].x + v[j].y * v[j].y) + (v[j].z * v[j].z + v[j].w * v[j].w); }
+        s = wave_sum(s);
+        u32x2* o8 = (u32x2*)(XN + (size_t)m * DM) + lane;
+#pragma unroll
+        for (int j = 0; j < 4; ++j) o8[64 * j] = (u32x2){cvt_pk_bf16(v[j].x, v[j].y), cvt_pk_bf16(v[j].z, v[j].w)};
+        if (lane == 0) SS[m] = s;
+    }
+}
 struct Ptrs {
-    const float *w_in, *qn, *kn, *pool_w, *pool_scale, *gm_norm, *gm_ws, *gm_b, *w_branch, *w_out, *w_gate, *w_up, *w_down;
+    const float *mix_g, *ffn_g, *w_in, *qn, *kn, *pool_w, *pool_scale, *gm_norm, *gm_ws, *gm_b, *w_branch, *w_out, *w_gate, *w_up, *w_down;
 };
 
 __device__ __forceinline__ void convert_weights(const Ptrs& P, unsigned char* ws, LAS float* scr, int gw, int ngw, int lane, int gtid, int ngt) {
@@ -417,14 +440,14 @@
             else if (tile <= 9) col0 = 1064 + (tile - 4) * 256 + sub * 32;
             else if (tile == 10) { col0 = sub == 0 ? 1024 : 1056; nv = sub == 0 ? 32 : (sub == 1 ? 8 : 0); }
             else col0 = 2600 + (tile - 11) * 256 + sub * 32;
-            cvt_item(P.w_in, DIN, col0, nv, 1024, WinT, rb * 32, kb, scr, lane); continue; }
+            cvt_item(P.w_in, DIN, col0, nv, 1024, WinT, rb * 32, kb, scr, lane, P.mix_g); continue; }
         r -= I_A;
         if (r < I_B) { const int rb = r >> 4, kb = r & 15; cvt_item(P.w_branch, 1024, rb * 32, 32, 1024, WbT, rb * 32, kb, scr, lane); continue; }
         r -= I_B;
         if (r < I_C) { const int rb = r >> 4, kb = r & 15; cvt_item(P.w_out, 1024, rb * 32, 32, 1024, WoutT, rb * 32, kb, scr, lane); continue; }
         r -= I_C;
         if (r < I_D) { const int rb = r >> 4, kb = r & 15, tile = rb >> 3, sub = rb & 7;
-            cvt_item((sub >> 2) ? P.w_up : P.w_gate, DFF, tile * 128 + (sub & 3) * 32, 32, 1024, WguT, rb * 32, kb, scr, lane); continue; }
+            cvt_item((sub >> 2) ? P.w_up : P.w_gate, DFF, tile * 128 + (sub & 3) * 32, 32, 1024, WguT, rb * 32, kb, scr, lane, P.ffn_g); continue; }
         r -= I_D;
         if (r < I_E) { const int rb = r / 44, kb = r % 44; cvt_item(P.w_down, 1024, rb * 32, 32, DFF, WdT, rb * 32, kb, scr, lane); continue; }
         r -= I_E;
@@ -436,8 +459,8 @@
 __device__ __forceinline__ unsigned mono_key(float s) { const unsigned b = __float_as_uint(s); return b ^ ((unsigned)((int)b >> 31) | 0x80000000u); }
 
 #define wr_lane(dst, sval, ln) asm volatile("s_nop 4\n\tv_writelane_b32 %0, %1, %2\n\ts_nop 1" : "+v"(dst) : "s"(sval), "n"(ln))
-template <int NBLK> __device__ __forceinline__ unsigned a1_bisect(const unsigned (&v)[64]) {
-    unsigned prefix = 0u;
+template <int NBLK> __device__ __forceinline__ unsigned a1_bisect(const unsigned (&v)[64], int& cpre) {
+    unsigned prefix = 0u; cpre = 0;
 #pragma unroll 1
     for (int bit = 31; bit >= 0; --bit) {
         const unsigned cand = prefix | (1u << bit);
@@ -452,7 +475,7 @@
             for (int k = 0; k < 8; ++k) cnt += __builtin_popcountll(bl[k]);
             __builtin_amdgcn_sched_barrier(0);
         }
-        if (cnt >= 256) { prefix = cand; if (cnt == 256) break; }
+        if (cnt >= 256) { prefix = cand; cpre = cnt; if (cnt == 256) break; }
     }
     return prefix;
 }
@@ -484,19 +507,14 @@
             for (int h = 0; h < 8; ++h) iqf[h] = *(const bf16x8*)(IQ + (size_t)(row0 + q) * 256 + h * 32 + 8 * g);
             { const f32x4 a = *(const f32x4*)(IW + (size_t)(row0 + q) * 8), bq = *(const f32x4*)(IW + (size_t)(row0 + q) * 8 + 4);
               wv[0] = a[0]; wv[1] = a[1]; wv[2] = a[2]; wv[3] = a[3]; wv[4] = bq[0]; wv[5] = bq[1]; wv[6] = bq[2]; wv[7] = bq[3]; }
-#ifndef REP_SC
-#define REP_SC 1
-#endif
-#pragma unroll 1
-            for (int rs_ = 0; rs_ < REP_SC; ++rs_)
-#pragma unroll
-            for (int blk = 0; blk < 8; ++blk) {
-                if (32 * blk + w <= qg) {
-                    bf16x8 kf[4];
-#pragma unroll
-                    for (int ii = 0; ii < 4; ++ii) { const int kt = 8 * (4 * blk + ii) + w; kf[ii] = *(const bf16x8*)(IK + (size_t)(b * SEQ + kt * 16 + q) * 32 + 8 * g); }
-#pragma unroll
-                    for (int ii = 0; ii < 4; ++ii) { const int i = 4 * blk + ii; const int kt = 8 * i + w;
+#pragma unroll
+            for (int blk = 0; blk < 4; ++blk) {
+                if (64 * blk + w <= qg) {
+                    bf16x8 kf[8];
+#pragma unroll
+                    for (int ii = 0; ii < 8; ++ii) { const int kt = 8 * (8 * blk + ii) + w; kf[ii] = *(const bf16x8*)(IK + (size_t)(b * SEQ + kt * 16 + q) * 32 + 8 * g); }
+#pragma unroll
+                    for (int ii = 0; ii < 8; ++ii) { const int i = 8 * blk + ii; const int kt = 8 * i + w;
                         f32x4 s = {0.f, 0.f, 0.f, 0.f};
 #pragma unroll
                         for (int h = 0; h < 8; ++h) { const f32x4 a = mfma16(kf[ii], iqf[h], (f32x4){0.f, 0.f, 0.f, 0.f});
@@ -507,7 +525,7 @@
                     }
                 } else {
 #pragma unroll
-                    for (int r = 0; r < 16; ++r) u[16 * blk + r] = 0u;
+                    for (int r = 0; r < 32; ++r) u[32 * blk + r] = 0u;
                 }
             }
         }
@@ -516,32 +534,48 @@
             if ((q >> 3) == half) {
                 unsigned* krow = keys + (q & 7) * A1_ROWF + 4 * g;
 #pragma unroll
-                for (int i = 0; i < 32; ++i) { const int kt = 8 * i + w; if (kt <= qg) *(u32x4*)(krow + kt * 16) = (u32x4){u[4 * i], u[4 * i + 1], u[4 * i + 2], u[4 * i + 3]}; }
+                for (int i = 0; i < 32; ++i) { const int kt = 8 * i + w; *(u32x4*)(krow + kt * 16) = (u32x4){u[4 * i], u[4 * i + 1], u[4 * i + 2], u[4 * i + 3]}; }
             }
             __syncthreads();
             {
-                const int qq = half * 8 + w; const unsigned* krow = keys + w * A1_ROWF + lane; const int nkeys = (qg + 1) * 16;
+                const int qq = half * 8 + w; const unsigned* krow = keys + w * A1_ROWF + lane;
                 unsigned v[64];
 #pragma unroll
                 for (int blk = 0; blk < 8; ++blk) {
                     if (nreg > blk * 8) {
 #pragma unroll
-                        for (int r = blk * 8; r < blk * 8 + 8; ++r) { const unsigned x = krow[64 * r]; v[r] = (64 * r + lane < nkeys) ? x : 0u; }
+                        for (int r = blk * 8; r < blk * 8 + 8; ++r) v[r] = krow[64 * r];
                     } else {
 #pragma unroll
                         for (int r = blk * 8; r < blk * 8 + 8; ++r) v[r] = 0u;
                     }
                 }
-                unsigned prefix;
+#ifndef REP_BIS
+#define REP_BIS 1
+#endif
+                unsigned prefix; int cpre = 0;
+#pragma unroll 1
+                for (int rb_ = 0; rb_ < REP_BIS; ++rb_)
                 switch ((nreg + 7) >> 3) {
-                    case 1: prefix = a1_bisect<1>(v); break; case 2: prefix = a1_bisect<2>(v); break; case 3: prefix = a1_bisect<3>(v); break; case 4: prefix = a1_bisect<4>(v); break;
-                    case 5: prefix = a1_bisect<5>(v); break; case 6: prefix = a1_bisect<6>(v); break; case 7: prefix = a1_bisect<7>(v); break; default: prefix = a1_bisect<8>(v); break;
+                    case 1: prefix = a1_bisect<1>(v, cpre); break; case 2: prefix = a1_bisect<2>(v, cpre); break; case 3: prefix = a1_bisect<3>(v, cpre); break; case 4: prefix = a1_bisect<4>(v, cpre); break;
+                    case 5: prefix = a1_bisect<5>(v, cpre); break; case 6: prefix = a1_bisect<6>(v, cpre); break; case 7: prefix = a1_bisect<7>(v, cpre); break; default: prefix = a1_bisect<8>(v, cpre); break;
                 }
                 const unsigned thr = prefix > 1u ? prefix : 1u;
                 unsigned mlo = 0u, mhi = 0u;
-#pragma unroll
-                for (int r = 0; r < 64; ++r) { const unsigned long long bal = __ballot(v[r] >= thr);
-                    wr_lane(mlo, (unsigned)bal, r); wr_lane(mhi, (unsigned)(bal >> 32), r); }
+                if (cpre == 256) {
+#pragma unroll
+                    for (int r = 0; r < 64; ++r) { const unsigned long long bal = __ballot(v[r] >= thr); wr_lane(mlo, (unsigned)bal, r); wr_lane(mhi, (unsigned)(bal >> 32), r); }
+                } else {
+                    int rem = 256;
+#pragma unroll
+                    for (int r = 0; r < 64; ++r) rem -= __builtin_popcountll(__ballot(v[r] > thr));
+#pragma unroll
+                    for (int r = 0; r < 64; ++r) { unsigned long long bal = __ballot(v[r] > thr); unsigned long long eq = __ballot(v[r] == thr);
+                        const int ne = __builtin_popcountll(eq);
+                        if (ne <= rem) { bal |= eq; rem -= ne; }
+                        else { while (rem > 0) { const unsigned long long low = eq & (0ull - eq); bal |= low; eq ^= low; --rem; } }
+                        wr_lane(mlo, (unsigned)bal, r); wr_lane(mhi, (unsigned)(bal >> 32), r); }
+                }
                 if (lane < nreg) *(u32x2*)(MASK + (size_t)(row0 + qq) * 256 + 4 * lane) = (u32x2){mlo, mhi};
             }
             __syncthreads();
@@ -571,7 +605,7 @@
         u32x4 kreg = *(const u32x4*)ksrc, vreg = *(const u32x4*)vsrc;
         *(u32x4*)(Kt + srow * 72 + sch * 8) = kreg; *(u32x4*)(Vt + srow * 72 + sch * 8) = vreg;
         u32x2 mcur = *(const u32x2*)mrow, mnext = mcur;
-        f32x4 o[4]; float lsum = 0.f;
+        f32x4 o[4]; float lsum = 0.f; const f32x4 negm = {-msh, -msh, -msh, -msh};
 #pragma unroll
         for (int d = 0; d < 4; ++d) o[d] = (f32x4){0.f, 0.f, 0.f, 0.f};
         __syncthreads();
@@ -586,11 +620,11 @@
                     const unsigned mw = p ? mcur.y : mcur.x;
                     const unsigned nib0 = (mw >> (4 * g)) & 15u, nib1 = (kt0 + 1 <= qgw) ? ((mw >> (16 + 4 * g)) & 15u) : 0u;
                     const bf16_t* kr0 = kb_ + (p * 32 + q) * 72 + 8 * g; const bf16_t* kr1 = kr0 + 16 * 72;
-                    f32x4 a0 = mfma16(*(const bf16x8*)kr0, qf[0], (f32x4){0.f, 0.f, 0.f, 0.f}); a0 = mfma16(*(const bf16x8*)(kr0 + 32), qf[1], a0);
-                    f32x4 a1 = mfma16(*(const bf16x8*)kr1, qf[0], (f32x4){0.f, 0.f, 0.f, 0.f}); a1 = mfma16(*(const bf16x8*)(kr1 + 32), qf[1], a1);
+                    f32x4 a0 = mfma16(*(const bf16x8*)kr0, qf[0], negm); a0 = mfma16(*(const bf16x8*)(kr0 + 32), qf[1], a0);
+                    f32x4 a1 = mfma16(*(const bf16x8*)kr1, qf[0], negm); a1 = mfma16(*(const bf16x8*)(kr1 + 32), qf[1], a1);
                     float p0[4], p1[4];
 #pragma unroll
-                    for (int j = 0; j < 4; ++j) { p0[j] = ((nib0 >> j) & 1u) ? __builtin_amdgcn_exp2f(a0[j] - msh) : 0.f; p1[j] = ((nib1 >> j) & 1u) ? __builtin_amdgcn_exp2f(a1[j] - msh) : 0.f; }
+                    for (int j = 0; j < 4; ++j) { p0[j] = ((nib0 >> j) & 1u) ? __builtin_amdgcn_exp2f(a0[j]) : 0.f; p1[j] = ((nib1 >> j) & 1u) ? __builtin_amdgcn_exp2f(a1[j]) : 0.f; }
                     lsum += ((p0[0] + p0[1]) + (p0[2] + p0[3])) + ((p1[0] + p1[1]) + (p1[2] + p1[3]));
                     const bf16x8 pf = mk8(cvt_pk_bf16(p0[0], p0[1]), cvt_pk_bf16(p0[2], p0[3]), cvt_pk_bf16(p1[0], p1[1]), cvt_pk_bf16(p1[2], p1[3]));
 #pragma unroll
@@ -892,24 +926,28 @@
 
 #define PHASE_VARS unsigned char* ws = WSP; int bid = blockIdx.x; asm volatile("" : "+s"(bid)); int G = gridDim.x; asm volatile("" : "+s"(G)); \
     const int tid = opq_tid(), lane = tid & 63, wave = __builtin_amdgcn_readfirstlane(tid >> 6); const int gw = bid * 8 + wave, ngw = G * 8; (void)ws; (void)lane; (void)gw; (void)ngw;
+#ifndef REP_ALL
+#define REP_ALL 1
+#endif
 #pragma unroll 1
-    for (int l = 0; l < 2; ++l) {
+    for (int ll = 0; ll < 2 * REP_ALL; ++ll) {
+        const int l = ll & 1;
         REPEAT(REP_P0) {
             PHASE_VARS
 #ifndef NO_CVT
-            Ptrs P;
+            Ptrs P; P.mix_g = INP(1) + l * DM; P.ffn_g = INP(12) + l * DM;
             P.w_in = INP(2) + (size_t)l * DM * DIN; P.qn = INP(3) + l * 64; P.kn = INP(4) + l * 64; P.pool_w = INP(5) + l * 4 * 64 * 64; P.pool_scale = INP(6) + l * 256;
             P.gm_norm = INP(7) + l * 256; P.gm_ws = INP(8) + l * 4 * 128 * 128; P.gm_b = INP(9) + l * 4 * 128; P.w_branch = INP(10) + (size_t)l * 4 * 256 * 1024;
             P.w_out = INP(11) + (size_t)l * 1024 * 1024; P.w_gate = INP(13) + (size_t)l * DM * DFF; P.w_up = INP(14) + (size_t)l * DM * DFF; P.w_down = INP(15) + (size_t)l * DFF * DM;
             convert_weights(P, ws, (LAS float*)(ldsl + wave * 8448), gw, ngw, lane, bid * 512 + tid, G * 512);
 #endif
-            rmsnorm_rows(l == 0 ? INP(0) : OUTP, INP(1) + l * DM, WSB(bf16_t, WS_XN), gw, ngw, lane);
+            if (l == 0) x_to_bf16_ss(INP(0), WSB(bf16_t, WS_XN), WSB(float, WS_SS0), gw, ngw, lane);
         }
         GSYNC();
         REPEAT(REP_P1) {
             PHASE_VARS
             pg8::Gemm g{WSB(bf16_t, WS_XN), WSB(bf16_t, WS_WIN), M_, NINP, DM}; pg8::StaticOrder S; S.init(M_, NINP, G, bid);
-            EpiIn E{ws, INP(3) + l * 64, INP(4) + l * 64};
+            EpiIn E{ws, INP(3) + l * 64, INP(4) + l * 64, WSB(float, WS_SS0)};
 #ifndef NO_G1
             pg8::gemm_phase<EpiIn, pg8::StaticOrder, true, true>(ldsl, g, S, E);
 #endif
@@ -917,6 +955,7 @@
         GSYNC();
         REPEAT(REP_A1) {
             PHASE_VARS
+            for (int i = bid * 512 + tid; i < M_; i += G * 512) { WSB(float, WS_SS0)[i] = 0.f; WSB(float, WS_SS1)[i] = 0.f; }
 #ifndef NO_A1
             phase_a1(lds, WSB(bf16_t, WS_IQ), WSB(bf16_t, WS_IK), WSB(float, WS_IW), WSB(unsigned short, WS_MASK), tid, bid, G);
 #endif
@@ -962,21 +1001,16 @@
         REPEAT(REP_WO) {
             PHASE_VARS
             pg8::Gemm g{WSB(bf16_t, WS_XN), WSB(bf16_t, WS_WOUT), M_, DM, DM}; pg8::StaticOrder S; S.init(M_, DM, G, bid);
-            EpiResid E{l == 0 ? INP(0) : OUTP, rep_ == REP_WO - 1 ? OUTP : WSB(float, WS_S)};
+            EpiResid E{l == 0 ? INP(0) : OUTP, OUTP, WSB(bf16_t, WS_S), WSB(float, WS_SS1), 1};
 #ifndef NO_G3
             pg8::gemm_phase<EpiResid, pg8::StaticOrder, true, true>(ldsl, g, S, E);
 #endif
-        }
-        GSYNC();
-        REPEAT(REP_N2) {
-            PHASE_VARS
-            rmsnorm_rows(OUTP, INP(12) + l * DM, WSB(bf16_t, WS_XN), gw, ngw, lane);
         }
         GSYNC();
         REPEAT(REP_UP) {
             PHASE_VARS
-            pg8::Gemm g{WSB(bf16_t, WS_XN), WSB(bf16_t, WS_WGU), M_, 2 * DFF, DM}; pg8::StaticOrder S; S.init(M_, 2 * DFF, G, bid);
-            EpiSwiGLU E{WSB(bf16_t, WS_R1)};
+            pg8::Gemm g{WSB(bf16_t, WS_S), WSB(bf16_t, WS_WGU), M_, 2 * DFF, DM}; pg8::StaticOrder S; S.init(M_, 2 * DFF, G, bid);
+            EpiSwiGLU E{WSB(bf16_t, WS_R1), WSB(float, WS_SS1)};
 #ifndef NO_G4
             pg8::gemm_phase<EpiSwiGLU, pg8::StaticOrder, true, true>(ldsl, g, S, E);
 #endif
@@ -985,12 +1019,12 @@
         REPEAT(REP_DN) {
             PHASE_VARS
             pg8::Gemm g{WSB(bf16_t, WS_R1), WSB(bf16_t, WS_WD), M_, DM, DFF}; pg8::StaticOrder S; S.init(M_, DM, G, bid);
-            float* o = OUTP; EpiResid E{o, rep_ == REP_DN - 1 ? o : WSB(float, WS_S)};
+            float* o = OUTP; EpiResid E{o, o, WSB(bf16_t, WS_XN), WSB(float, WS_SS0), l == 0 ? 1 : 0};
 #ifndef NO_G3
             pg8::gemm_phase<EpiResid, pg8::StaticOrder, true, true>(ldsl, g, S, E);
 #endif
         }
-        if (l == 0) GSYNC();
+        if (ll + 1 < 2 * REP_ALL) GSYNC();
     }
 }
 
```

After: 2.063 ms. About the same (-0.8%).
